# Performance work log

Hardware: AMD Instinct MI355X
Metric: run time of the kernel (lower is better)

The kernel has to match this reference:

```python
"""Hybrid bidirectional encoder trunk: 4 interleaved layers (HGRN2 -> 2-D neighbourhood attention -> MLA -> HGRN2).

Each layer: x += 0.5*SwiGLU(RMSNorm(x)); x += Mixer_(i mod 3)(RMSNorm(x)); x += 0.5*SwiGLU(RMSNorm(x)).
Input x: (BATCH, SEQ, D_MODEL) float32. Output: (BATCH, SEQ, D_MODEL).
"""
import jax, jax.numpy as jnp
from jax import lax
import numpy as np

D_MODEL = 1024
BATCH = 8
SEQ = 4096
DEPTH = 4

N_MIXERS = 3
GRID_W = 64
D_FF = 2816
NORM_EPS = 1e-6
HG_HEADS = 8
HG_DK = D_MODEL // HG_HEADS
HG_DV = D_MODEL // HG_HEADS
HG_CHUNK = 16
NA_HEADS = 16
NA_HEAD_DIM = D_MODEL // NA_HEADS
NA_WIN_R = 8
NA_WIN_C = 16
MLA_HEADS = 16
MLA_Q_LORA = 768
MLA_KV_LORA = 256
MLA_NOPE = 64
MLA_ROPE = 32
MLA_V = 64
ROPE_THETA = 10000.0
Q_BLOCK = 128
N_A = (DEPTH + 2) // 3
N_B = (DEPTH + 1) // 3
N_C = DEPTH // 3
NEG_INF = -1e30


def _rms_norm(x, g):
    xf = x.astype(jnp.float32)
    y = xf * lax.rsqrt(jnp.mean(xf * xf, axis=-1, keepdims=True) + NORM_EPS)
    return (y * g.astype(jnp.float32)).astype(x.dtype)


def _swiglu(x, w_gu, w_down):
    g, u = jnp.split(x @ w_gu, 2, axis=-1)
    return (jax.nn.silu(g) * u) @ w_down


def _rope(x, pos):
    half = x.shape[-1] // 2
    inv_freq = ROPE_THETA ** (-jnp.arange(half, dtype=jnp.float32) / half)
    ang = pos.astype(jnp.float32)[:, None] * inv_freq[None, :]
    cos = jnp.cos(ang)[:, None, :]
    sin = jnp.sin(ang)[:, None, :]
    xf = x.astype(jnp.float32)
    x1, x2 = xf[..., :half], xf[..., half:]
    return jnp.concatenate([x1 * cos - x2 * sin, x2 * cos + x1 * sin], axis=-1).astype(x.dtype)


def _gla_chunk_scan(q, k, v, logf):
    H, T, dk = q.shape
    dv = v.shape[-1]
    n = T // HG_CHUNK
    q = q.reshape(H, n, HG_CHUNK, dk)
    k = k.reshape(H, n, HG_CHUNK, dk)
    v = v.reshape(H, n, HG_CHUNK, dv)
    b = jnp.cumsum(logf.reshape(H, n, HG_CHUNK, dk), axis=2)
    tri = np.tril(np.ones((HG_CHUNK, HG_CHUNK), dtype=bool))[:, :, None]
    diff = b[:, :, :, None, :] - b[:, :, None, :, :]
    decay = jnp.where(tri, jnp.exp(jnp.where(tri, diff, 0.0)), 0.0)
    attn = jnp.einsum('hntd,hntsd,hnsd->hnts', q, decay, k)
    o_intra = jnp.einsum('hnts,hnsv->hntv', attn, v)
    b_last = b[:, :, -1, :]
    q_inter = q * jnp.exp(b)
    k_inter = k * jnp.exp(b_last[:, :, None, :] - b)
    chunk_kv = jnp.einsum('hncd,hncv->hndv', k_inter, v)

    def step(state, inp):
        q_c, dl, kv_c = inp
        o_c = jnp.einsum('hcd,hdv->hcv', q_c, state)
        state = jnp.exp(dl)[..., None] * state + kv_c
        return state, o_c

    s0 = jnp.zeros((H, dk, dv), q.dtype)
    _, o_inter = lax.scan(step, s0, (q_inter.transpose(1, 0, 2, 3), b_last.transpose(1, 0, 2), chunk_kv.transpose(1, 0, 2, 3)))
    o = o_intra + o_inter.transpose(1, 0, 2, 3)
    return o.reshape(H, T, dv)


def _hgrn2_mixer(h, w_in, g_norm, w_out, lb):
    B, T, _ = h.shape
    q, zf, zb, i, g = jnp.split(h @ w_in, 5, axis=-1)

    def to_heads(t, d):
        return t.reshape(B, T, HG_HEADS, d).transpose(0, 2, 1, 3).astype(jnp.float32)

    lbh = lb.astype(jnp.float32).reshape(HG_HEADS, 1, HG_DK)
    log_lb = jnp.log(lbh)
    log_1m_lb = jnp.log1p(-lbh)

    def forget(z):
        logf = jnp.logaddexp(log_lb, log_1m_lb + jax.nn.log_sigmoid(to_heads(z, HG_DK)))
        return 1.0 - jnp.exp(logf), logf

    k_f, logf_f = forget(zf)
    k_b, logf_b = forget(zb)
    qh = to_heads(q, HG_DK) * (HG_DK ** -0.5)
    vh = to_heads(i, HG_DV)

    def per_seq(a):
        q_s, kf_s, lf_s, kb_s, lbw_s, v_s = a
        fwd = _gla_chunk_scan(q_s, kf_s, v_s, lf_s)
        bwd = _gla_chunk_scan(q_s[:, ::-1], kb_s[:, ::-1], v_s[:, ::-1], lbw_s[:, ::-1])[:, ::-1]
        return fwd + bwd

    o = lax.map(per_seq, (qh, k_f, logf_f, k_b, logf_b, vh))
    o = o.transpose(0, 2, 1, 3)
    gh = g.reshape(B, T, HG_HEADS, HG_DV).astype(jnp.float32)
    o = _rms_norm(o, g_norm) * jax.nn.silu(gh)
    return o.reshape(B, T, D_MODEL).astype(h.dtype) @ w_out


def _na_mixer(h, w_in, q_norm, k_norm, rpb, w_out):
    B, T, _ = h.shape
    rows = T // GRID_W
    win_r = min(NA_WIN_R, rows)
    q, k, v = jnp.split(h @ w_in, 3, axis=-1)
    shp = (B, rows, GRID_W, NA_HEADS, NA_HEAD_DIM)
    q = _rms_norm(q.reshape(shp), q_norm)
    k = _rms_norm(k.reshape(shp), k_norm)
    v = v.reshape(shp)
    cols = np.arange(GRID_W)
    col_start = np.clip(cols - NA_WIN_C // 2, 0, GRID_W - NA_WIN_C)
    col_mask = (cols[None, :] >= col_start[:, None]) & (cols[None, :] < col_start[:, None] + NA_WIN_C)
    col_off = np.clip(cols[None, :] - cols[:, None] + NA_WIN_C - 1, 0, 2 * NA_WIN_C - 2)
    rpb_cols = rpb.astype(jnp.float32)[:, :, col_off]
    scale = NA_HEAD_DIM ** -0.5

    def attend_row(r):
        r0 = jnp.clip(r - win_r // 2, 0, rows - win_r)
        q_r = lax.dynamic_index_in_dim(q, r, axis=1, keepdims=False)
        k_blk = lax.dynamic_slice_in_dim(k, r0, win_r, axis=1)
        v_blk = lax.dynamic_slice_in_dim(v, r0, win_r, axis=1)
        s = jnp.einsum('bqhd,brkhd->bhqrk', q_r, k_blk).astype(jnp.float32) * scale
        row_off = r0 + jnp.arange(win_r) - r + NA_WIN_R - 1
        bias = jnp.take(rpb_cols, row_off, axis=1).transpose(0, 2, 1, 3)
        s = jnp.where(col_mask[:, None, :], s + bias, NEG_INF)
        p = jax.nn.softmax(s.reshape(B, NA_HEADS, GRID_W, win_r * GRID_W), axis=-1)
        p = p.reshape(B, NA_HEADS, GRID_W, win_r, GRID_W).astype(v.dtype)
        return jnp.einsum('bhqrk,brkhd->bqhd', p, v_blk)

    o = lax.map(attend_row, jnp.arange(rows))
    o = o.transpose(1, 0, 2, 3, 4).reshape(B, T, D_MODEL)
    return o @ w_out


def _dense_attention_blocks(q, k, v):
    B, T, H, dqk = q.shape
    n_blk = T // Q_BLOCK
    scale = dqk ** -0.5
    q_blocks = q.reshape(B, n_blk, Q_BLOCK, H, dqk).transpose(1, 0, 2, 3, 4)

    def attend(q_b):
        s = jnp.einsum('bqhd,bkhd->bhqk', q_b, k).astype(jnp.float32) * scale
        p = jax.nn.softmax(s, axis=-1).astype(v.dtype)
        return jnp.einsum('bhqk,bkhd->bqhd', p, v)

    o = lax.map(attend, q_blocks)
    return o.transpose(1, 0, 2, 3, 4).reshape(B, T, H * v.shape[-1])


def _mla_mixer(h, w_in, q_a_norm, w_uq, kv_a_norm, w_ukv, q_norm, k_norm, w_out):
    B, T, _ = h.shape
    c = h @ w_in
    c_q = c[..., :MLA_Q_LORA]
    c_kv = c[..., MLA_Q_LORA:MLA_Q_LORA + MLA_KV_LORA]
    k_rope = c[..., MLA_Q_LORA + MLA_KV_LORA:]
    q = (_rms_norm(c_q, q_a_norm) @ w_uq).reshape(B, T, MLA_HEADS, MLA_NOPE + MLA_ROPE)
    kv = (_rms_norm(c_kv, kv_a_norm) @ w_ukv).reshape(B, T, MLA_HEADS, MLA_NOPE + MLA_V)
    k_rope = jnp.broadcast_to(k_rope[:, :, None, :], (B, T, MLA_HEADS, MLA_ROPE))
    k = jnp.concatenate([kv[..., :MLA_NOPE], k_rope], axis=-1)
    v = kv[..., MLA_NOPE:]
    q = _rms_norm(q, q_norm)
    k = _rms_norm(k, k_norm)
    pos = jnp.arange(T)
    q = jnp.concatenate([q[..., :MLA_NOPE], _rope(q[..., MLA_NOPE:], pos)], axis=-1)
    k = jnp.concatenate([k[..., :MLA_NOPE], _rope(k[..., MLA_NOPE:], pos)], axis=-1)
    return _dense_attention_blocks(q, k, v) @ w_out


def setup_inputs(seed: int = 0) -> dict:
    key = jax.random.key(seed)
    ks = iter(jax.random.split(key, 32))

    def nrm(shape, scale):
        return jax.random.normal(next(ks), shape, jnp.float32) * scale

    def gain(shape):
        return 1.0 + nrm(shape, 0.02)

    D = D_MODEL
    qk_dim = MLA_NOPE + MLA_ROPE
    return {
        'x': nrm((BATCH, SEQ, D), 1.0),
        'ffn1_norm': gain((DEPTH, D)),
        'ffn1_w_gu': nrm((DEPTH, D, 2 * D_FF), D ** -0.5),
        'ffn1_w_down': nrm((DEPTH, D_FF, D), D_FF ** -0.5),
        'mix_norm': gain((DEPTH, D)),
        'ffn2_norm': gain((DEPTH, D)),
        'ffn2_w_gu': nrm((DEPTH, D, 2 * D_FF), D ** -0.5),
        'ffn2_w_down': nrm((DEPTH, D_FF, D), D_FF ** -0.5),
        'hg_lb_logits': nrm((DEPTH, HG_HEADS * HG_DK), 0.5),
        'hg_w_in': nrm((N_A, D, 5 * D), D ** -0.5),
        'hg_g_norm': gain((N_A, HG_DV)),
        'hg_w_out': nrm((N_A, D, D), D ** -0.5),
        'na_w_in': nrm((N_B, D, 3 * D), D ** -0.5),
        'na_q_norm': gain((N_B, NA_HEAD_DIM)),
        'na_k_norm': gain((N_B, NA_HEAD_DIM)),
        'na_rpb': nrm((N_B, NA_HEADS, 2 * NA_WIN_R - 1, 2 * NA_WIN_C - 1), 0.2),
        'na_w_out': nrm((N_B, D, D), D ** -0.5),
        'mla_w_in': nrm((N_C, D, MLA_Q_LORA + MLA_KV_LORA + MLA_ROPE), D ** -0.5),
        'mla_q_a_norm': gain((N_C, MLA_Q_LORA)),
        'mla_w_uq': nrm((N_C, MLA_Q_LORA, MLA_HEADS * qk_dim), MLA_Q_LORA ** -0.5),
        'mla_kv_a_norm': gain((N_C, MLA_KV_LORA)),
        'mla_w_ukv': nrm((N_C, MLA_KV_LORA, MLA_HEADS * (MLA_NOPE + MLA_V)), MLA_KV_LORA ** -0.5),
        'mla_q_norm': gain((N_C, qk_dim)),
        'mla_k_norm': gain((N_C, qk_dim)),
        'mla_w_out': nrm((N_C, MLA_HEADS * MLA_V, D), (MLA_HEADS * MLA_V) ** -0.5),
    }


def reference(x, ffn1_norm, ffn1_w_gu, ffn1_w_down, mix_norm, ffn2_norm, ffn2_w_gu, ffn2_w_down,
              hg_lb_logits, hg_w_in, hg_g_norm, hg_w_out,
              na_w_in, na_q_norm, na_k_norm, na_rpb, na_w_out,
              mla_w_in, mla_q_a_norm, mla_w_uq, mla_kv_a_norm, mla_w_ukv, mla_q_norm, mla_k_norm, mla_w_out):
    gam = jnp.cumsum(jax.nn.softmax(hg_lb_logits.astype(jnp.float32), axis=0), axis=0)
    lb_all = gam - gam[0:1]
    ia = ib = ic = 0
    for layer in range(DEPTH):
        x = x + 0.5 * _swiglu(_rms_norm(x, ffn1_norm[layer]), ffn1_w_gu[layer], ffn1_w_down[layer])
        h = _rms_norm(x, mix_norm[layer])
        kind = layer % N_MIXERS
        if kind == 0:
            y = _hgrn2_mixer(h, hg_w_in[ia], hg_g_norm[ia], hg_w_out[ia], lb_all[layer])
            ia += 1
        elif kind == 1:
            y = _na_mixer(h, na_w_in[ib], na_q_norm[ib], na_k_norm[ib], na_rpb[ib], na_w_out[ib])
            ib += 1
        else:
            y = _mla_mixer(h, mla_w_in[ic], mla_q_a_norm[ic], mla_w_uq[ic], mla_kv_a_norm[ic], mla_w_ukv[ic],
                           mla_q_norm[ic], mla_k_norm[ic], mla_w_out[ic])
            ic += 1
        x = x + y
        x = x + 0.5 * _swiglu(_rms_norm(x, ffn2_norm[layer]), ffn2_w_gu[layer], ffn2_w_down[layer])
    return x
```

## Files before the change

### kernel.hip

```cpp
#include <hip/hip_runtime.h>
#include <hip/hip_cooperative_groups.h>
#include <cstdio>
#include <cstdint>
namespace cg = cooperative_groups;

#ifndef MULTI_LAUNCH
#define MULTI_LAUNCH 0
#endif

typedef unsigned short u16;
typedef unsigned int u32;
using bf16x8 = __attribute__((ext_vector_type(8))) short;
using bf16x4 = __attribute__((ext_vector_type(4))) short;
using f32x4 = __attribute__((ext_vector_type(4))) float;
using u32x2 = __attribute__((ext_vector_type(2))) unsigned int;
using u32x4 = __attribute__((ext_vector_type(4))) unsigned int;

#define DI __device__ __forceinline__
#define MFMA32(a, b, c) __builtin_amdgcn_mfma_f32_16x16x32_bf16((a), (b), (c), 0, 0, 0)

constexpr int MTOK = 32768;
constexpr float EPS = 1e-6f;
constexpr float LOG2E = 1.4426950408889634f;

constexpr size_t MiB = 1048576;
constexpr size_t OFF_WGU1 = 0;
constexpr size_t OFF_WDN1 = 11534336;
constexpr size_t OFF_WGU2 = 17301504;
constexpr size_t OFF_WDN2 = 28835840;
constexpr size_t OFF_WMIX = 34603008;
constexpr size_t OFF_TAB = 47185920;
constexpr size_t OFF_BAR = OFF_TAB + 786432;
constexpr size_t OFF_H = 46 * MiB;
constexpr size_t OFF_R = 110 * MiB;
constexpr size_t WS_NEED = 500 * MiB;

struct Params {
  const float* x; const float* ffn1_norm; const float* ffn1_w_gu; const float* ffn1_w_down;
  const float* mix_norm; const float* ffn2_norm; const float* ffn2_w_gu; const float* ffn2_w_down;
  const float* hg_lb_logits; const float* hg_w_in; const float* hg_g_norm; const float* hg_w_out;
  const float* na_w_in; const float* na_q_norm; const float* na_k_norm; const float* na_rpb; const float* na_w_out;
  const float* mla_w_in; const float* mla_q_a_norm; const float* mla_w_uq; const float* mla_kv_a_norm; const float* mla_w_ukv;
  const float* mla_q_norm; const float* mla_k_norm; const float* mla_w_out;
  float* X; char* ws; int lo; int hi;
};

DI u32 f2bf(float x) { u32 u = __float_as_uint(x); u += 0x7fffu + ((u >> 16) & 1u); return u >> 16; }
typedef __bf16 bf16v2 __attribute__((ext_vector_type(2)));
typedef float f32v2 __attribute__((ext_vector_type(2)));
DI u32 pack2(float a, float b) { f32v2 v = {a, b}; bf16v2 r = __builtin_convertvector(v, bf16v2); return __builtin_bit_cast(u32, r); }
DI float bflo(u32 w) { return __uint_as_float(w << 16); }
DI float bfhi(u32 w) { return __uint_as_float(w & 0xffff0000u); }
DI float bfget(const u32x4& v, int e) { u32 w = v[e >> 1]; return (e & 1) ? bfhi(w) : bflo(w); }
DI u32x2 pack4(const f32x4& v) { u32x2 r; r[0] = pack2(v[0], v[1]); r[1] = pack2(v[2], v[3]); return r; }
DI bf16x8 pack8(const f32x4& a, const f32x4& b) {
  u32x4 r; r[0] = pack2(a[0], a[1]); r[1] = pack2(a[2], a[3]); r[2] = pack2(b[0], b[1]); r[3] = pack2(b[2], b[3]);
  return __builtin_bit_cast(bf16x8, r);
}
DI bf16x8 cat4(const bf16x4& lo, const bf16x4& hi) { return __builtin_shufflevector(lo, hi, 0, 1, 2, 3, 4, 5, 6, 7); }
DI float wave_sum(float v) {
#pragma unroll
  for (int o = 32; o > 0; o >>= 1) v += __shfl_xor(v, o);
  return v;
}
DI float sigmoidf_(float z) { return 1.f / (1.f + __expf(-z)); }
DI float siluf_(float z) { return z / (1.f + __expf(-z)); }
DI int otid() { int t = threadIdx.x; asm volatile("" : "+v"(t)); return t; }
DI f32x4 zero4() { f32x4 z = {0.f, 0.f, 0.f, 0.f}; return z; }

DI void init_tables(const Params& p) {
  float* LB = (float*)(p.ws + OFF_TAB); float* RC = LB + 4096; float* RS = RC + 65536;
  const int gt = blockIdx.x * 256 + otid(), gs = gridDim.x * 256;
  for (int c = gt; c < 1024; c += gs) {
    float l0 = p.hg_lb_logits[c], l1 = p.hg_lb_logits[1024 + c], l2 = p.hg_lb_logits[2048 + c], l3 = p.hg_lb_logits[3072 + c];
    float mx = fmaxf(fmaxf(l0, l1), fmaxf(l2, l3));
    float e0 = expf(l0 - mx), e1 = expf(l1 - mx), e2 = expf(l2 - mx), e3 = expf(l3 - mx);
    float inv = 1.f / (e0 + e1 + e2 + e3);
    LB[c] = 0.f; LB[1024 + c] = e1 * inv; LB[2048 + c] = (e1 + e2) * inv; LB[3072 + c] = (e1 + e2 + e3) * inv;
  }
  for (int i = gt; i < 65536; i += gs) {
    int t = i >> 4, j = i & 15;
    float inv = exp2f(-(float)j * (13.287712379549449f / 16.f));
    float ang = (float)t * inv;
    double a = (double)ang;
    double k = rint(a * 0.15915494309189535);
    float r = (float)(a - k * 6.283185307179586);
    RC[i] = __cosf(r); RS[i] = __sinf(r);
  }
}

DI void cvt_tiles(const float* __restrict__ src, u16* __restrict__ dst, int K, int N, int Nd, int mode, char* smem) {
  float* tile = (float*)smem;
  const int tk = K >> 6, tn = Nd >> 6, tid = otid();
  for (int t = blockIdx.x; t < tk * tn; t += gridDim.x) {
    const int k0 = (t % tk) << 6, n0 = (t / tk) << 6;
    {
      const int nl = tid & 63, kq = tid >> 6;
      const int nd = n0 + nl;
      int col = nd;
      if (mode == 1) { int a = nd >> 5, r = nd & 31; col = a * 16 + (r & 15) + ((r >= 16) ? 2816 : 0); }
      const bool ok = col < N;
#pragma unroll
      for (int i = 0; i < 16; ++i) {
        int kl = kq + 4 * i;
        tile[kl * 65 + nl] = ok ? src[(size_t)(k0 + kl) * N + col] : 0.f;
      }
    }
    __syncthreads();
    {
      const int kp = (tid & 31) * 2, nq = tid >> 5;
#pragma unroll
      for (int i = 0; i < 8; ++i) {
        int n = nq + 8 * i;
        *(u32*)(dst + (size_t)(n0 + n) * K + k0 + kp) = pack2(tile[kp * 65 + n], tile[(kp + 1) * 65 + n]);
      }
    }
    __syncthreads();
  }
}

DI void cvt_layer(const Params& p, int layer, char* smem) {
  const int kind = layer % 3, mi = layer / 3;
  char* ws = p.ws;
  for (int task = 0; task < 8; ++task) {
    const float* src = nullptr; size_t off = 0; int K = 0, N = 0, Nd = 0, mode = 0;
    if (task == 0) { src = p.ffn1_w_gu + (size_t)layer * 1024 * 5632; off = OFF_WGU1; K = 1024; N = 5632; Nd = 5632; mode = 1; }
    else if (task == 1) { src = p.ffn1_w_down + (size_t)layer * 2816 * 1024; off = OFF_WDN1; K = 2816; N = 1024; Nd = 1024; }
    else if (task == 2) { src = p.ffn2_w_gu + (size_t)layer * 1024 * 5632; off = OFF_WGU2; K = 1024; N = 5632; Nd = 5632; mode = 1; }
    else if (task == 3) { src = p.ffn2_w_down + (size_t)layer * 2816 * 1024; off = OFF_WDN2; K = 2816; N = 1024; Nd = 1024; }
    else if (kind == 0) {
      if (task == 4) { src = p.hg_w_in + (size_t)mi * 1024 * 5120; off = OFF_WMIX; K = 1024; N = 5120; Nd = 5120; }
      else if (task == 5) { src = p.hg_w_out + (size_t)mi * 1024 * 1024; off = OFF_WMIX + 10485760; K = 1024; N = 1024; Nd = 1024; }
    } else if (kind == 1) {
      if (task == 4) { src = p.na_w_in + (size_t)mi * 1024 * 3072; off = OFF_WMIX; K = 1024; N = 3072; Nd = 3072; }
      else if (task == 5) { src = p.na_w_out + (size_t)mi * 1024 * 1024; off = OFF_WMIX + 6291456; K = 1024; N = 1024; Nd = 1024; }
    } else {
      if (task == 4) { src = p.mla_w_in + (size_t)mi * 1024 * 1056; off = OFF_WMIX; K = 1024; N = 1056; Nd = 1152; }
      else if (task == 5) { src = p.mla_w_uq + (size_t)mi * 768 * 1536; off = OFF_WMIX + 2359296; K = 768; N = 1536; Nd = 1536; }
      else if (task == 6) { src = p.mla_w_ukv + (size_t)mi * 256 * 2048; off = OFF_WMIX + 4718592; K = 256; N = 2048; Nd = 2048; }
      else if (task == 7) { src = p.mla_w_out + (size_t)mi * 1024 * 1024; off = OFF_WMIX + 5767168; K = 1024; N = 1024; Nd = 1024; }
    }
    if (src) cvt_tiles(src, (u16*)(ws + off), K, N, Nd, mode, smem);
  }
}

DI void norm_phase(const float* __restrict__ src, const float* __restrict__ gain, u16* __restrict__ dst, float* copy_dst, int rows) {
  const int lane = otid() & 63, wid = otid() >> 6;
  f32x4 g[4];
#pragma unroll
  for (int i = 0; i < 4; ++i) g[i] = *(const f32x4*)(gain + i * 256 + lane * 4);
  const int stride = gridDim.x * 4;
  for (int row = blockIdx.x * 4 + wid; row < rows; row += stride * 4) {
    f32x4 v[4][4];
#pragma unroll
    for (int j = 0; j < 4; ++j) {
      const int rj = row + j * stride;
      if (rj < rows) {
#pragma unroll
        for (int i = 0; i < 4; ++i) v[j][i] = *(const f32x4*)(src + (size_t)rj * 1024 + i * 256 + lane * 4);
      }
    }
#pragma unroll
    for (int j = 0; j < 4; ++j) {
      const int rj = row + j * stride;
      if (rj < rows) {
        float ss = 0.f;
#pragma unroll
        for (int i = 0; i < 4; ++i) ss += v[j][i][0] * v[j][i][0] + v[j][i][1] * v[j][i][1] + v[j][i][2] * v[j][i][2] + v[j][i][3] * v[j][i][3];
        ss = wave_sum(ss);
        const float rstd = rsqrtf(ss * (1.f / 1024.f) + EPS);
#pragma unroll
        for (int i = 0; i < 4; ++i) {
          f32x4 y = v[j][i] * rstd * g[i];
          *(u32x2*)(dst + (size_t)rj * 1024 + i * 256 + lane * 4) = pack4(y);
          if (copy_dst) *(f32x4*)(copy_dst + (size_t)rj * 1024 + i * 256 + lane * 4) = v[j][i];
        }
      }
    }
  }
}

#define GLDS16(gp, lp) __builtin_amdgcn_global_load_lds((const unsigned*)(gp), (unsigned*)(lp), 16, 0, 0)

constexpr int G_STAGE = 24576, G_WOFF = 16384, G_NS = 3, G_MT = 8;

template <class Epi>
DI void gemm_phase(const u16* __restrict__ A, int lda, const u16* __restrict__ W, int K, int Mrows, int Ncols, const Epi& epi, char* smem) {
  const int mtn = Mrows >> 8, ntn = Ncols >> 7;
  const int ntiles = mtn * ntn, nk = K >> 5;
  constexpr int GM = 16;
  const int bid = blockIdx.x, gsz = gridDim.x;
  const int my_tiles = bid < ntiles ? (ntiles - bid + gsz - 1) / gsz : 0;
  const int total = my_tiles * nk;
  if (total > 0) {
    const int tid = otid(), lane = tid & 63, wid = tid >> 6;
    const int wm = wid >> 1, wn = wid & 1, fr = lane & 15, fq = lane >> 4;
    f32x4 acc[4][G_MT];
#pragma unroll
    for (int i = 0; i < 4; ++i)
#pragma unroll
      for (int j = 0; j < G_MT; ++j) acc[i][j] = zero4();
    const int lrow = tid >> 2, lc = (tid & 3) ^ ((tid >> 4) & 3);
    char* sdst = smem + tid * 16;
    const int ro = (fq ^ (fr >> 2)) * 16;
    const char* sa_rd = smem + (wm * 128 + fr) * 64 + ro;
    const char* sw_rd = smem + G_WOFF + (wn * 64 + fr) * 64 + ro;
    int ij = 0, ik = 0;
    const u16 *ga, *gw;
    {
      const int tile = bid, group = tile / (GM * ntn), rem = tile % (GM * ntn);
      const int mt = group * GM + (rem % GM), nt = rem / GM;
      ga = A + ((size_t)mt * 256 + lrow) * lda + lc * 8; gw = W + ((size_t)nt * 128 + lrow) * K + lc * 8;
    }
    __builtin_amdgcn_s_barrier();
    asm volatile("" ::: "memory");
#define G_ISSUE(SLOT) do { \
      const int k0_ = ik << 5; char* sd_ = sdst + (SLOT) * G_STAGE; \
      _Pragma("unroll") for (int i = 0; i < 4; ++i) GLDS16(ga + (size_t)(64 * i) * lda + k0_, sd_ + i * 4096); \
      _Pragma("unroll") for (int i = 0; i < 2; ++i) GLDS16(gw + (size_t)(64 * i) * K + k0_, sd_ + G_WOFF + i * 4096); \
      if (++ik == nk) { ik = 0; ++ij; if (ij < my_tiles) { \
        const int tile = bid + ij * gsz, group = tile / (GM * ntn), rem = tile % (GM * ntn); \
        const int mt = group * GM + (rem % GM), nt = rem / GM; \
        ga = A + ((size_t)mt * 256 + lrow) * lda + lc * 8; gw = W + ((size_t)nt * 128 + lrow) * K + lc * 8; } } } while (0)
    G_ISSUE(0);
    if (total > 1) G_ISSUE(1);
    int slot = 0, ck = 0, cj = 0;
    for (int step = 0; step < total; ++step) {
      if (step + 1 < total) asm volatile("s_waitcnt vmcnt(6)" ::: "memory");
      else asm volatile("s_waitcnt vmcnt(0)" ::: "memory");
      __builtin_amdgcn_s_barrier();
      asm volatile("" ::: "memory");
      if (step + 2 < total) {
        int is = slot + 2; if (is >= G_NS) is -= G_NS;
        G_ISSUE(is);
      }
      const int cur = slot * G_STAGE;
      bf16x8 af[G_MT], wf[4];
#pragma unroll
      for (int i = 0; i < 4; ++i) wf[i] = *(const bf16x8*)(sw_rd + cur + i * 1024);
#pragma unroll
      for (int i = 0; i < 4; ++i) af[i] = *(const bf16x8*)(sa_rd + cur + i * 1024);
      __builtin_amdgcn_sched_barrier(0);
      acc[0][0] = MFMA32(wf[0], af[0], acc[0][0]);
      __builtin_amdgcn_sched_barrier(0);
#pragma unroll
      for (int i = 4; i < G_MT; ++i) af[i] = *(const bf16x8*)(sa_rd + cur + i * 1024);
      __builtin_amdgcn_sched_barrier(0);
#pragma unroll
      for (int mt = 0; mt < 4; ++mt)
#pragma unroll
        for (int nt = 0; nt < 4; ++nt) if (mt + nt > 0) acc[nt][mt] = MFMA32(wf[nt], af[mt], acc[nt][mt]);
      __builtin_amdgcn_sched_barrier(0);
#pragma unroll
      for (int mt = 4; mt < G_MT; ++mt)
#pragma unroll
        for (int nt = 0; nt < 4; ++nt) acc[nt][mt] = MFMA32(wf[nt], af[mt], acc[nt][mt]);
      if (++slot == G_NS) slot = 0;
      if (++ck == nk) {
        const int tile = bid + cj * gsz, group = tile / (GM * ntn), rem = tile % (GM * ntn);
        const int mt = group * GM + (rem % GM), nt = rem / GM;
        epi(acc, mt * 256 + wm * 128, nt * 128 + wn * 64, fr, fq);
#pragma unroll
        for (int i = 0; i < 4; ++i)
#pragma unroll
          for (int j = 0; j < G_MT; ++j) acc[i][j] = zero4();
        ck = 0; ++cj;
      }
    }
#undef G_ISSUE
  }
  __syncthreads();
}

struct EpiSwiglu {
  u16* act;
  DI void operator()(f32x4 (&acc)[4][G_MT], int mb, int nb, int fr, int fq) const {
#pragma unroll
    for (int mt = 0; mt < G_MT; ++mt) {
      const int m = mb + mt * 16 + fr;
#pragma unroll
      for (int np = 0; np < 2; ++np) {
        const f32x4 g = acc[2 * np][mt], u = acc[2 * np + 1][mt];
        f32x4 r;
#pragma unroll
        for (int j = 0; j < 4; ++j) r[j] = siluf_(g[j]) * u[j];
        const int jc = (nb >> 1) + np * 16 + fq * 4;
        *(u32x2*)(act + (size_t)m * 2816 + jc) = pack4(r);
      }
    }
  }
};

struct EpiResid {
  float* X; float scale;
  DI void operator()(f32x4 (&acc)[4][G_MT], int mb, int nb, int fr, int fq) const {
#pragma unroll
    for (int mt = 0; mt < G_MT; ++mt) {
      const int m = mb + mt * 16 + fr;
#pragma unroll
      for (int nt = 0; nt < 4; ++nt) {
        f32x4* ptr = (f32x4*)(X + (size_t)m * 1024 + nb + nt * 16 + fq * 4);
        f32x4 v = *ptr;
        v += acc[nt][mt] * scale;
        *ptr = v;
      }
    }
  }
};

struct EpiStore {
  u16* out; int ldo; int nmax;
  DI void operator()(f32x4 (&acc)[4][G_MT], int mb, int nb, int fr, int fq) const {
#pragma unroll
    for (int mt = 0; mt < G_MT; ++mt) {
      const int m = mb + mt * 16 + fr;
#pragma unroll
      for (int nt = 0; nt < 4; ++nt) {
        const int n = nb + nt * 16 + fq * 4;
        if (n < nmax) *(u32x2*)(out + (size_t)m * ldo + n) = pack4(acc[nt][mt]);
      }
    }
  }
};

struct EpiHgIn {
  u16 *Q, *LFf, *LFb, *V, *G; const float* lb;
  DI void operator()(f32x4 (&acc)[4][G_MT], int mb, int nb, int fr, int fq) const {
    const int seg = nb >> 10, c0 = nb & 1023;
    u16* dst = seg == 0 ? Q : seg == 1 ? LFf : seg == 2 ? LFb : seg == 3 ? V : G;
#pragma unroll
    for (int mt = 0; mt < G_MT; ++mt) {
      const int m = mb + mt * 16 + fr;
#pragma unroll
      for (int nt = 0; nt < 4; ++nt) {
        const int c = c0 + nt * 16 + fq * 4;
        f32x4 a = acc[nt][mt], r;
        if (seg == 0) r = a * 0.08838834764831845f;
        else if (seg == 3) r = a;
        else if (seg == 4) {
#pragma unroll
          for (int j = 0; j < 4; ++j) r[j] = siluf_(a[j]);
        } else {
          const f32x4 l4 = *(const f32x4*)(lb + c);
#pragma unroll
          for (int j = 0; j < 4; ++j) {
            float z = fminf(fmaxf(a[j], -30.f), 30.f);
            float f = l4[j] + (1.f - l4[j]) * sigmoidf_(z);
            r[j] = __logf(f);
          }
        }
        *(u32x2*)(dst + (size_t)m * 1024 + c) = pack4(r);
      }
    }
  }
};

struct EpiNaIn {
  u16 *Q, *K, *VT; const float *qn, *kn;
  DI void operator()(f32x4 (&acc)[4][G_MT], int mb, int nb, int fr, int fq) const {
    const int seg = nb >> 10, h = (nb & 1023) >> 6;
    if (seg < 2) {
      u16* dst = seg == 0 ? Q : K;
      const float* gn = seg == 0 ? qn : kn;
      const float sc = seg == 0 ? 0.125f * LOG2E : 1.f;
#pragma unroll
      for (int mt = 0; mt < G_MT; ++mt) {
        const int m = mb + mt * 16 + fr;
        float ss = 0.f;
#pragma unroll
        for (int nt = 0; nt < 4; ++nt)
#pragma unroll
          for (int j = 0; j < 4; ++j) ss += acc[nt][mt][j] * acc[nt][mt][j];
        ss += __shfl_xor(ss, 16); ss += __shfl_xor(ss, 32);
        const float rstd = rsqrtf(ss * (1.f / 64.f) + EPS) * sc;
#pragma unroll
        for (int nt = 0; nt < 4; ++nt) {
          const int d = nt * 16 + fq * 4;
          const f32x4 g4 = *(const f32x4*)(gn + d);
          f32x4 r = acc[nt][mt] * rstd * g4;
          *(u32x2*)(dst + (size_t)m * 1024 + h * 64 + d) = pack4(r);
        }
      }
    } else {
#pragma unroll
      for (int mt = 0; mt < G_MT; ++mt) {
        const int m = mb + mt * 16 + fr;
        const int b = m >> 12, t = m & 4095;
#pragma unroll
        for (int nt = 0; nt < 4; ++nt)
#pragma unroll
          for (int j = 0; j < 4; ++j) {
            const int d = nt * 16 + fq * 4 + j;
            VT[((size_t)((b * 16 + h) * 64 + d)) * 4096 + t] = (u16)f2bf(acc[nt][mt][j]);
          }
      }
    }
  }
};

struct HgBufs {
  u16 *Q, *LFf, *LFb, *V, *G, *QIf, *QIb, *KITf, *KITb, *VTc, *OI, *OF, *OB, *Y;
  float *DECf, *DECb;
};

DI void hg_prep_phase(const HgBufs& hb, char* smem) {
  u32x4 rq, rf, rb, rv;
  {
    const int item0 = blockIdx.x, tid0 = otid();
    if (item0 < 8192) {
      const size_t g0 = ((size_t)(item0 >> 11) * 4096 + ((item0 >> 3) & 255) * 16 + (tid0 >> 4)) * 1024 + (item0 & 7) * 128 + (tid0 & 15) * 8;
      rq = *(const u32x4*)(hb.Q + g0); rf = *(const u32x4*)(hb.LFf + g0); rb = *(const u32x4*)(hb.LFb + g0); rv = *(const u32x4*)(hb.V + g0);
    }
  }
  for (int item = blockIdx.x; item < 8192; item += gridDim.x) {
  const int h = item & 7, n = (item >> 3) & 255, b = item >> 11;
  float* sq = (float*)smem; float* sbf = sq + 2112; float* sbb = sbf + 2112; float* skf = sbb + 2112;
  float* skb = skf + 2112; float* sv = skb + 2112; float* sP = sv + 2112; float* sA = sP + 5120;
  const int tid = otid();
  const int row = tid >> 4, c8 = (tid & 15) * 8;
  const size_t tok0 = (size_t)b * 4096 + n * 16;
  const size_t gidx = (tok0 + row) * 1024 + h * 128 + c8;
  {
#pragma unroll
    for (int e = 0; e < 8; ++e) {
      const int o = row * 132 + c8 + e;
      const float lf = bfget(rf, e), lb_ = bfget(rb, e);
      sq[o] = bfget(rq, e); sbf[o] = lf; sbb[o] = lb_;
      skf[o] = 1.f - __expf(lf); skb[o] = 1.f - __expf(lb_); sv[o] = bfget(rv, e);
    }
  }
  {
    const int nx = item + gridDim.x;
    if (nx < 8192) {
      const size_t g1 = ((size_t)(nx >> 11) * 4096 + ((nx >> 3) & 255) * 16 + row) * 1024 + (nx & 7) * 128 + c8;
      rq = *(const u32x4*)(hb.Q + g1); rf = *(const u32x4*)(hb.LFf + g1); rb = *(const u32x4*)(hb.LFb + g1); rv = *(const u32x4*)(hb.V + g1);
    }
  }
  __syncthreads();
  if (tid < 128) {
    const int d = tid; float a = 0.f;
#pragma unroll
    for (int t = 0; t < 16; ++t) { a += sbf[t * 132 + d]; sbf[t * 132 + d] = a; }
    hb.DECf[((size_t)b * 256 + n) * 1024 + h * 128 + d] = __expf(a);
  } else {
    const int d = tid - 128; float a = 0.f;
#pragma unroll
    for (int t = 15; t >= 0; --t) { a += sbb[t * 132 + d]; sbb[t * 132 + d] = a; }
    hb.DECb[((size_t)b * 256 + n) * 1024 + h * 128 + d] = __expf(a);
  }
  __syncthreads();
  {
    u32x4 of, ob;
#pragma unroll
    for (int e2 = 0; e2 < 4; ++e2) {
      const int o = row * 132 + c8 + 2 * e2;
      const float q0 = sq[o], q1 = sq[o + 1];
      of[e2] = pack2(q0 * __expf(sbf[o]), q1 * __expf(sbf[o + 1]));
      ob[e2] = pack2(q0 * __expf(sbb[o]), q1 * __expf(sbb[o + 1]));
    }
    *(u32x4*)(hb.QIf + gidx) = of; *(u32x4*)(hb.QIb + gidx) = ob;
  }
  {
    const int d = tid >> 1, t8 = (tid & 1) * 8;
    const float blf = sbf[15 * 132 + d], blb = sbb[d];
    u32x4 kf, kb, vv;
#pragma unroll
    for (int e2 = 0; e2 < 4; ++e2) {
      const int o0 = (t8 + 2 * e2) * 132 + d, o1 = o0 + 132;
      kf[e2] = pack2(skf[o0] * __expf(blf - sbf[o0]), skf[o1] * __expf(blf - sbf[o1]));
      kb[e2] = pack2(skb[o0] * __expf(blb - sbb[o0]), skb[o1] * __expf(blb - sbb[o1]));
      vv[e2] = pack2(sv[o0], sv[o1]);
    }
    const size_t cidx = (((size_t)(b * 8 + h) * 256 + n) * 128 + d) * 16 + t8;
    *(u32x4*)(hb.KITf + cidx) = kf; *(u32x4*)(hb.KITb + cidx) = kb; *(u32x4*)(hb.VTc + cidx) = vv;
  }
  {
    const int s = tid >> 4, dg = tid & 15, d0 = dg * 8, sw0 = (tid >> 6) * 4;
    float w[8];
    {
      const f32x4 a = *(const f32x4*)(skf + s * 132 + d0), b2 = *(const f32x4*)(skf + s * 132 + d0 + 4);
#pragma unroll
      for (int e = 0; e < 4; ++e) { w[e] = a[e]; w[4 + e] = b2[e]; }
    }
    float pdiag = 0.f;
    for (int t = sw0; t < 16; ++t) {
      if (t > s) {
        const f32x4 a = *(const f32x4*)(skf + t * 132 + d0), b2 = *(const f32x4*)(skf + t * 132 + d0 + 4);
#pragma unroll
        for (int e = 0; e < 4; ++e) { w[e] *= (1.f - a[e]); w[4 + e] *= (1.f - b2[e]); }
      }
      const f32x4 q0 = *(const f32x4*)(sq + t * 132 + d0), q1 = *(const f32x4*)(sq + t * 132 + d0 + 4);
      float part = 0.f;
#pragma unroll
      for (int e = 0; e < 4; ++e) part += q0[e] * w[e] + q1[e] * w[4 + e];
      if (t == s) pdiag = part;
      else if (t > s) sP[(t * 16 + s) * 20 + dg] = part;
    }
    {
      const f32x4 a = *(const f32x4*)(skb + s * 132 + d0), b2 = *(const f32x4*)(skb + s * 132 + d0 + 4);
#pragma unroll
      for (int e = 0; e < 4; ++e) { w[e] = a[e]; w[4 + e] = b2[e]; }
    }
    for (int t = sw0 + 3; t >= 0; --t) {
      if (t < s) {
        const f32x4 a = *(const f32x4*)(skb + t * 132 + d0), b2 = *(const f32x4*)(skb + t * 132 + d0 + 4);
#pragma unroll
        for (int e = 0; e < 4; ++e) { w[e] *= (1.f - a[e]); w[4 + e] *= (1.f - b2[e]); }
      }
      const f32x4 q0 = *(const f32x4*)(sq + t * 132 + d0), q1 = *(const f32x4*)(sq + t * 132 + d0 + 4);
      float part = 0.f;
#pragma unroll
      for (int e = 0; e < 4; ++e) part += q0[e] * w[e] + q1[e] * w[4 + e];
      if (t == s) sP[(s * 16 + s) * 20 + dg] = pdiag + part;
      else if (t < s) sP[(t * 16 + s) * 20 + dg] = part;
    }
  }
  __syncthreads();
  {
    const int t = tid >> 4, s = tid & 15;
    const float* pp = sP + (t * 16 + s) * 20;
    const f32x4 p0 = *(const f32x4*)pp, p1 = *(const f32x4*)(pp + 4), p2 = *(const f32x4*)(pp + 8), p3 = *(const f32x4*)(pp + 12);
    const f32x4 ps = (p0 + p1) + (p2 + p3);
    sA[t * 17 + s] = (ps[0] + ps[1]) + (ps[2] + ps[3]);
  }
  __syncthreads();
  {
    float o[8];
#pragma unroll
    for (int e = 0; e < 8; ++e) o[e] = 0.f;
#pragma unroll
    for (int s = 0; s < 16; ++s) {
      const float a = sA[row * 17 + s];
      const f32x4 v0 = *(const f32x4*)(sv + s * 132 + c8), v1 = *(const f32x4*)(sv + s * 132 + c8 + 4);
#pragma unroll
      for (int e = 0; e < 4; ++e) { o[e] += a * v0[e]; o[4 + e] += a * v1[e]; }
    }
    u32x4 r; r[0] = pack2(o[0], o[1]); r[1] = pack2(o[2], o[3]); r[2] = pack2(o[4], o[5]); r[3] = pack2(o[6], o[7]);
    *(u32x4*)(hb.OI + gidx) = r;
  }
  __syncthreads();
  }
}

constexpr int SC_NS = 6, SC_STAGE = 12288;
DI void scan_issue(char* smem, int slot, const u16* QI, const u16* KIT, const u16* VTc, const float* DEC, int b, int h, int vg, int n, int tid) {
  char* st = smem + slot * SC_STAGE + tid * 16;
  const size_t tok0 = (size_t)b * 4096 + n * 16;
  const int row = tid >> 4, lc = (tid & 15) ^ row;
  GLDS16(QI + (tok0 + row) * 1024 + h * 128 + lc * 8, st);
  const size_t cb = ((size_t)(b * 8 + h) * 256 + n) * 2048;
  GLDS16(KIT + cb + tid * 8, st + 4096);
  const float* dp = DEC + ((size_t)b * 256 + n) * 1024 + h * 128;
  const void* g3 = tid < 128 ? (const void*)(VTc + cb + vg * 1024 + tid * 8) : (const void*)(dp + ((tid - 128) & 31) * 4);
  GLDS16(g3, st + 8192);
}

struct ScanRegs { bf16x8 qa[4]; bf16x8 ka[8]; bf16x8 vb; };

DI void scan_read(ScanRegs& r, const char* st, int wid, int fr, int fq) {
#pragma unroll
  for (int ks = 0; ks < 4; ++ks) {
    const int l0 = 4 * ks + (fq >> 1), l1 = l0 + 2;
    const bf16x4 lo = *(const bf16x4*)(st + fr * 256 + ((l0 ^ fr) * 16) + (fq & 1) * 8);
    const bf16x4 hi = *(const bf16x4*)(st + fr * 256 + ((l1 ^ fr) * 16) + (fq & 1) * 8);
    r.qa[ks] = cat4(lo, hi);
  }
  r.vb = *(const bf16x8*)(st + 8192 + (wid * 16 + fr) * 32 + (fq & 1) * 16);
#pragma unroll
  for (int dt = 0; dt < 8; ++dt) r.ka[dt] = *(const bf16x8*)(st + 4096 + (dt * 16 + fr) * 32 + (fq & 1) * 16);
}

DI void scan_compute(f32x4 (&S)[8], ScanRegs& r, const f32x4 (&dc)[8], u16* op, int fq) {
  const bf16x8 z8 = {0, 0, 0, 0, 0, 0, 0, 0};
  if (fq >= 2) r.vb = z8;
  f32x4 o0 = zero4(), o1 = zero4();
  o0 = MFMA32(r.qa[0], pack8(S[0], S[1]), o0);
  o1 = MFMA32(r.qa[1], pack8(S[2], S[3]), o1);
  o0 = MFMA32(r.qa[2], pack8(S[4], S[5]), o0);
  o1 = MFMA32(r.qa[3], pack8(S[6], S[7]), o1);
#pragma unroll
  for (int dt = 0; dt < 8; ++dt) {
    if (fq >= 2) r.ka[dt] = z8;
    S[dt] = S[dt] * dc[dt];
    S[dt] = MFMA32(r.ka[dt], r.vb, S[dt]);
  }
  const f32x4 o = o0 + o1;
  const u32 w0 = pack2(o[0], o[1]), w1 = pack2(o[2], o[3]);
  asm volatile("global_store_short %0, %1, off" :: "v"(op), "v"(w0) : "memory");
  asm volatile("global_store_short_d16_hi %0, %1, off" :: "v"(op + 1024), "v"(w0) : "memory");
  asm volatile("global_store_short %0, %1, off" :: "v"(op + 2048), "v"(w1) : "memory");
  asm volatile("global_store_short_d16_hi %0, %1, off" :: "v"(op + 3072), "v"(w1) : "memory");
}

DI void hg_scan_phase(const HgBufs& hb, char* smem) {
  const int tid = otid(), lane = tid & 63, wid = tid >> 6, fr = lane & 15, fq = lane >> 4;
  for (int item = blockIdx.x; item < 128; item += gridDim.x) {
    const int vg = item & 1, dir = (item >> 1) & 1, h = (item >> 2) & 7, b = item >> 5;
    const u16* QI = dir ? hb.QIb : hb.QIf; const u16* KIT = dir ? hb.KITb : hb.KITf;
    const float* DEC = dir ? hb.DECb : hb.DECf; u16* Oout = dir ? hb.OB : hb.OF;
    const int vs = vg * 4 + wid;
    u16* obase = Oout + ((size_t)b * 4096 + fq * 4) * 1024 + h * 128 + vs * 16 + fr;
    f32x4 S[8];
#pragma unroll
    for (int i = 0; i < 8; ++i) S[i] = zero4();
#pragma unroll
    for (int s = 0; s < SC_NS - 1; ++s) scan_issue(smem, s, QI, KIT, hb.VTc, DEC, b, h, vg, dir ? 255 - s : s, tid);
    asm volatile("s_waitcnt vmcnt(12)" ::: "memory");
    __builtin_amdgcn_s_barrier();
    asm volatile("" ::: "memory");
    ScanRegs ra, rb;
    scan_read(ra, smem, wid, fr, fq);
    int slot = 0;
#define SCAN_STEP(STEP, CUR, NXT) do { \
      const int step_ = (STEP); \
      if (step_ < 4) asm volatile("s_waitcnt vmcnt(9) lgkmcnt(0)" ::: "memory"); \
      else asm volatile("s_waitcnt vmcnt(25) lgkmcnt(0)" ::: "memory"); \
      __builtin_amdgcn_s_barrier(); \
      asm volatile("" ::: "memory"); \
      { const int ns_ = min(step_ + SC_NS - 1, 255); \
        int is_ = slot + SC_NS - 1; if (is_ >= SC_NS) is_ -= SC_NS; \
        scan_issue(smem, is_, QI, KIT, hb.VTc, DEC, b, h, vg, dir ? 255 - ns_ : ns_, tid); } \
      f32x4 dc_[8]; \
      { const char* st_ = smem + slot * SC_STAGE + 8192 + 2048 + fq * 16; \
        _Pragma("unroll") for (int dt = 0; dt < 8; ++dt) dc_[dt] = *(const f32x4*)(st_ + dt * 64); } \
      int nslot_ = slot + 1; if (nslot_ == SC_NS) nslot_ = 0; \
      if (step_ + 1 < 256) scan_read(NXT, smem + nslot_ * SC_STAGE, wid, fr, fq); \
      { const int n_ = dir ? 255 - step_ : step_; \
        scan_compute(S, CUR, dc_, obase + (size_t)n_ * 16 * 1024, fq); } \
      slot = nslot_; } while (0)
    for (int step = 0; step < 256; step += 2) {
      SCAN_STEP(step, ra, rb);
      SCAN_STEP(step + 1, rb, ra);
    }
#undef SCAN_STEP
    asm volatile("s_waitcnt vmcnt(0)" ::: "memory");
    __syncthreads();
  }
}

DI void hg_combine_phase(const HgBufs& hb, const float* __restrict__ gnorm, int rows) {
  const int lane = otid() & 63, wid = otid() >> 6;
  const int h = lane >> 3, c16 = (lane & 7) * 16;
  const int stride = gridDim.x * 4;
  f32x4 gn[4];
#pragma unroll
  for (int i = 0; i < 4; ++i) gn[i] = *(const f32x4*)(gnorm + c16 + i * 4);
  for (int row = blockIdx.x * 4 + wid; row < rows; row += stride * 2) {
    u32x4 ra[2][2], rf[2][2], rb[2][2], rg[2][2];
#pragma unroll
    for (int j = 0; j < 2; ++j) {
      const int rj = row + j * stride;
      if (rj < rows) {
        const size_t g = (size_t)rj * 1024 + h * 128 + c16;
#pragma unroll
        for (int half = 0; half < 2; ++half) {
          ra[j][half] = *(const u32x4*)(hb.OI + g + half * 8); rf[j][half] = *(const u32x4*)(hb.OF + g + half * 8);
          rb[j][half] = *(const u32x4*)(hb.OB + g + half * 8); rg[j][half] = *(const u32x4*)(hb.G + g + half * 8);
        }
      }
    }
#pragma unroll
    for (int j = 0; j < 2; ++j) {
      const int rj = row + j * stride;
      if (rj < rows) {
        const size_t g = (size_t)rj * 1024 + h * 128 + c16;
        float o[16]; float ss = 0.f;
#pragma unroll
        for (int half = 0; half < 2; ++half)
#pragma unroll
          for (int e = 0; e < 8; ++e) { float v = bfget(ra[j][half], e) + bfget(rf[j][half], e) + bfget(rb[j][half], e); o[half * 8 + e] = v; ss += v * v; }
        ss += __shfl_xor(ss, 1); ss += __shfl_xor(ss, 2); ss += __shfl_xor(ss, 4);
        const float rstd = rsqrtf(ss * (1.f / 128.f) + EPS);
#pragma unroll
        for (int half = 0; half < 2; ++half) {
          u32x4 r;
#pragma unroll
          for (int e2 = 0; e2 < 4; ++e2) {
            const int e = half * 8 + 2 * e2;
            r[e2] = pack2(o[e] * rstd * gn[e >> 2][e & 3] * bfget(rg[j][half], 2 * e2), o[e + 1] * rstd * gn[(e + 1) >> 2][(e + 1) & 3] * bfget(rg[j][half], 2 * e2 + 1));
          }
          *(u32x4*)(hb.Y + g + half * 8) = r;
        }
      }
    }
  }
}

DI void na_attn_item(const u16* __restrict__ Q, const u16* __restrict__ K, const u16* __restrict__ VT, const float* __restrict__ rpb, u16* __restrict__ O, int item, int fr, int fq) {
  const int qt = item & 3, h = (item >> 2) & 15, r = (item >> 6) & 63, b = item >> 12;
  const int r0 = min(max(r - 4, 0), 56);
  const int cw0 = qt == 0 ? 0 : qt == 1 ? 8 : qt == 2 ? 24 : 32;
  const size_t tokq = (size_t)b * 4096 + r * 64 + qt * 16 + fr;
  bf16x8 qf[2];
#pragma unroll
  for (int ks = 0; ks < 2; ++ks) qf[ks] = *(const bf16x8*)(Q + tokq * 1024 + h * 64 + ks * 32 + fq * 8);
  f32x4 s[8][2];
#pragma unroll
  for (int kr = 0; kr < 8; ++kr)
#pragma unroll
    for (int hf = 0; hf < 2; ++hf) {
      const size_t tokk = (size_t)b * 4096 + (r0 + kr) * 64 + cw0 + hf * 16 + fr;
      const bf16x8 k0 = *(const bf16x8*)(K + tokk * 1024 + h * 64 + fq * 8);
      const bf16x8 k1 = *(const bf16x8*)(K + tokk * 1024 + h * 64 + 32 + fq * 8);
      f32x4 a = MFMA32(k0, qf[0], zero4());
      s[kr][hf] = MFMA32(k1, qf[1], a);
    }
  const int qc = qt * 16 + fr;
  const int cs = min(max(qc - 8, 0), 48);
  float mx = -1e30f;
#pragma unroll
  for (int kr = 0; kr < 8; ++kr) {
    const float* rp = rpb + (h * 15 + (r0 + kr - r + 7)) * 31;
#pragma unroll
    for (int hf = 0; hf < 2; ++hf)
#pragma unroll
      for (int j = 0; j < 4; ++j) {
        const int kc = cw0 + hf * 16 + fq * 4 + j;
        const bool valid = (kc >= cs) && (kc < cs + 16);
        const int ci = min(max(kc - qc + 15, 0), 30);
        const float v = valid ? s[kr][hf][j] + rp[ci] * LOG2E : -1e30f;
        s[kr][hf][j] = v; mx = fmaxf(mx, v);
      }
  }
  mx = fmaxf(mx, __shfl_xor(mx, 16)); mx = fmaxf(mx, __shfl_xor(mx, 32));
  float l = 0.f;
#pragma unroll
  for (int kr = 0; kr < 8; ++kr)
#pragma unroll
    for (int hf = 0; hf < 2; ++hf)
#pragma unroll
      for (int j = 0; j < 4; ++j) { const float pv = __builtin_amdgcn_exp2f(s[kr][hf][j] - mx); s[kr][hf][j] = pv; l += pv; }
  l += __shfl_xor(l, 16); l += __shfl_xor(l, 32);
  f32x4 o[4];
#pragma unroll
  for (int dt = 0; dt < 4; ++dt) o[dt] = zero4();
#pragma unroll
  for (int kr = 0; kr < 8; ++kr) {
    const bf16x8 pp = pack8(s[kr][0], s[kr][1]);
#pragma unroll
    for (int dt = 0; dt < 4; ++dt) {
      const u16* vp = VT + ((size_t)((b * 16 + h) * 64 + dt * 16 + fr)) * 4096 + (r0 + kr) * 64 + cw0 + fq * 4;
      const bf16x8 vf = cat4(*(const bf16x4*)vp, *(const bf16x4*)(vp + 16));
      o[dt] = MFMA32(vf, pp, o[dt]);
    }
  }
  const float inv = 1.f / l;
#pragma unroll
  for (int dt = 0; dt < 4; ++dt) *(u32x2*)(O + tokq * 1024 + h * 64 + dt * 16 + fq * 4) = pack4(o[dt] * inv);
}

DI void mla_norm_phase(const u16* __restrict__ CRAW, const float* __restrict__ gq, const float* __restrict__ gkv, u16* __restrict__ CQN, u16* __restrict__ CKVN, float* __restrict__ KROPE) {
  const int lane = otid() & 63, wid = otid() >> 6;
  for (int row = blockIdx.x * 4 + wid; row < MTOK; row += gridDim.x * 4) {
    const u16* c = CRAW + (size_t)row * 1056;
    f32x4 v[3]; float ss = 0.f;
#pragma unroll
    for (int i = 0; i < 3; ++i) {
      const u32x2 w = *(const u32x2*)(c + i * 256 + lane * 4);
      v[i][0] = bflo(w[0]); v[i][1] = bfhi(w[0]); v[i][2] = bflo(w[1]); v[i][3] = bfhi(w[1]);
      ss += v[i][0] * v[i][0] + v[i][1] * v[i][1] + v[i][2] * v[i][2] + v[i][3] * v[i][3];
    }
    ss = wave_sum(ss);
    const float rq = rsqrtf(ss * (1.f / 768.f) + EPS);
#pragma unroll
    for (int i = 0; i < 3; ++i) {
      const f32x4 g4 = *(const f32x4*)(gq + i * 256 + lane * 4);
      *(u32x2*)(CQN + (size_t)row * 768 + i * 256 + lane * 4) = pack4(v[i] * rq * g4);
    }
    {
      const u32x2 w = *(const u32x2*)(c + 768 + lane * 4);
      f32x4 k; k[0] = bflo(w[0]); k[1] = bfhi(w[0]); k[2] = bflo(w[1]); k[3] = bfhi(w[1]);
      float s2 = wave_sum(k[0] * k[0] + k[1] * k[1] + k[2] * k[2] + k[3] * k[3]);
      const float rk = rsqrtf(s2 * (1.f / 256.f) + EPS);
      const f32x4 g4 = *(const f32x4*)(gkv + lane * 4);
      *(u32x2*)(CKVN + (size_t)row * 256 + lane * 4) = pack4(k * rk * g4);
    }
    if (lane < 8) {
      const u32x2 w = *(const u32x2*)(c + 1024 + lane * 4);
      f32x4 k; k[0] = bflo(w[0]); k[1] = bfhi(w[0]); k[2] = bflo(w[1]); k[3] = bfhi(w[1]);
      *(f32x4*)(KROPE + (size_t)row * 32 + lane * 4) = k;
    }
  }
}

DI void mla_prep_phase(u16* __restrict__ Q, const u16* __restrict__ KVRAW, const float* __restrict__ KROPE, u16* __restrict__ Kout,
                       const float* __restrict__ gq, const float* __restrict__ gk, const float* __restrict__ RC, const float* __restrict__ RS) {
  const int lane = otid() & 63, wid = otid() >> 6;
  const int h = lane >> 2, sub = lane & 3;
  const float QS = 0.10206207261596577f * LOG2E;
  for (int m = blockIdx.x * 4 + wid; m < MTOK; m += gridDim.x * 4) {
    const int t = m & 4095;
    const f32x4 cs = *(const f32x4*)(RC + t * 16 + sub * 4), sn = *(const f32x4*)(RS + t * 16 + sub * 4);
#pragma unroll
    for (int which = 0; which < 2; ++which) {
      float nope[16]; f32x4 ra, rb;
      u16* dstp = (which == 0 ? Q : Kout) + (size_t)m * 1536 + h * 96;
      const float* gn = which == 0 ? gq : gk;
      if (which == 0) {
        const u32x4 w0 = *(const u32x4*)(dstp + sub * 16), w1 = *(const u32x4*)(dstp + sub * 16 + 8);
#pragma unroll
        for (int e = 0; e < 8; ++e) { nope[e] = bfget(w0, e); nope[8 + e] = bfget(w1, e); }
        const u32x2 a2 = *(const u32x2*)(dstp + 64 + sub * 4), b2 = *(const u32x2*)(dstp + 80 + sub * 4);
        ra[0] = bflo(a2[0]); ra[1] = bfhi(a2[0]); ra[2] = bflo(a2[1]); ra[3] = bfhi(a2[1]);
        rb[0] = bflo(b2[0]); rb[1] = bfhi(b2[0]); rb[2] = bflo(b2[1]); rb[3] = bfhi(b2[1]);
      } else {
        const u16* kp = KVRAW + (size_t)m * 2048 + h * 128 + sub * 16;
        const u32x4 w0 = *(const u32x4*)kp, w1 = *(const u32x4*)(kp + 8);
#pragma unroll
        for (int e = 0; e < 8; ++e) { nope[e] = bfget(w0, e); nope[8 + e] = bfget(w1, e); }
        ra = *(const f32x4*)(KROPE + (size_t)m * 32 + sub * 4);
        rb = *(const f32x4*)(KROPE + (size_t)m * 32 + 16 + sub * 4);
      }
      float ss = 0.f;
#pragma unroll
      for (int e = 0; e < 16; ++e) ss += nope[e] * nope[e];
#pragma unroll
      for (int e = 0; e < 4; ++e) ss += ra[e] * ra[e] + rb[e] * rb[e];
      ss += __shfl_xor(ss, 1); ss += __shfl_xor(ss, 2);
      const float rstd = rsqrtf(ss * (1.f / 96.f) + EPS) * (which == 0 ? QS : 1.f);
      u32x4 o0, o1;
#pragma unroll
      for (int e2 = 0; e2 < 4; ++e2) {
        o0[e2] = pack2(nope[2 * e2] * rstd * gn[sub * 16 + 2 * e2], nope[2 * e2 + 1] * rstd * gn[sub * 16 + 2 * e2 + 1]);
        o1[e2] = pack2(nope[8 + 2 * e2] * rstd * gn[sub * 16 + 8 + 2 * e2], nope[9 + 2 * e2] * rstd * gn[sub * 16 + 9 + 2 * e2]);
      }
      f32x4 oa, ob;
#pragma unroll
      for (int e = 0; e < 4; ++e) {
        const float a = ra[e] * rstd * gn[64 + sub * 4 + e], bq = rb[e] * rstd * gn[80 + sub * 4 + e];
        oa[e] = a * cs[e] - bq * sn[e];
        ob[e] = bq * cs[e] + a * sn[e];
      }
      *(u32x4*)(dstp + sub * 16) = o0; *(u32x4*)(dstp + sub * 16 + 8) = o1;
      *(u32x2*)(dstp + 64 + sub * 4) = pack4(oa); *(u32x2*)(dstp + 80 + sub * 4) = pack4(ob);
    }
  }
}

DI void mla_vt_phase(const u16* __restrict__ KVRAW, u16* __restrict__ VT, char* smem) {
  u16* tile = (u16*)smem;
  const int tid = otid();
  for (int item = blockIdx.x; item < 8192; item += gridDim.x) {
    const int tt = item & 63, bh = item >> 6, b = bh >> 4, h = bh & 15;
    {
      const int row = tid >> 2, part = tid & 3;
      const u16* src = KVRAW + ((size_t)b * 4096 + tt * 64 + row) * 2048 + h * 128 + 64 + part * 16;
      const u32x4 w0 = *(const u32x4*)src, w1 = *(const u32x4*)(src + 8);
      u32* d32 = (u32*)(tile + row * 66 + part * 16);
#pragma unroll
      for (int e = 0; e < 4; ++e) { d32[e] = w0[e]; d32[4 + e] = w1[e]; }
    }
    __syncthreads();
    {
      const int d = tid >> 2, tp = (tid & 3) * 16;
      u32x4 o0, o1;
#pragma unroll
      for (int e2 = 0; e2 < 4; ++e2) {
        o0[e2] = (u32)tile[(tp + 2 * e2) * 66 + d] | ((u32)tile[(tp + 2 * e2 + 1) * 66 + d] << 16);
        o1[e2] = (u32)tile[(tp + 8 + 2 * e2) * 66 + d] | ((u32)tile[(tp + 9 + 2 * e2) * 66 + d] << 16);
      }
      u16* dst = VT + ((size_t)(bh * 64 + d)) * 4096 + tt * 64 + tp;
      *(u32x4*)dst = o0; *(u32x4*)(dst + 8) = o1;
    }
    __syncthreads();
  }
}

constexpr int FA_KROW = 208, FA_VROW = 144, FA_KT = 64 * FA_KROW, FA_BUF = FA_KT + 64 * FA_VROW;
DI void mla_attn_item(const u16* __restrict__ Q, const u16* __restrict__ Kb, const u16* __restrict__ VT, u16* __restrict__ O, int item, char* smem) {
  const int qb = item & 15, bh = item >> 4, b = bh >> 4, h = bh & 15;
  const int tid = otid(), lane = tid & 63, wid = tid >> 6, fr = lane & 15, fq = lane >> 4;
  bf16x8 qf[4][3];
#pragma unroll
  for (int qt = 0; qt < 4; ++qt) {
    const size_t tq = (size_t)b * 4096 + qb * 256 + wid * 64 + qt * 16 + fr;
#pragma unroll
    for (int ks = 0; ks < 3; ++ks) qf[qt][ks] = *(const bf16x8*)(Q + tq * 1536 + h * 96 + ks * 32 + fq * 8);
  }
  f32x4 o[4][4];
#pragma unroll
  for (int i = 0; i < 4; ++i)
#pragma unroll
    for (int j = 0; j < 4; ++j) o[i][j] = zero4();
  float mrun[4] = {-1e30f, -1e30f, -1e30f, -1e30f}, lrun[4] = {0.f, 0.f, 0.f, 0.f};
  const u16* kg[3]; int ks_off[3];
#pragma unroll
  for (int i = 0; i < 3; ++i) {
    const int c = tid + 256 * i, row = c / 12, kc = c % 12;
    kg[i] = Kb + ((size_t)b * 4096 + row) * 1536 + h * 96 + kc * 8;
    ks_off[i] = row * FA_KROW + kc * 16;
  }
  const u16* vg[2]; int vs_off[2];
#pragma unroll
  for (int i = 0; i < 2; ++i) {
    const int c = tid + 256 * i, d = c >> 3, kc = c & 7;
    vg[i] = VT + ((size_t)(bh * 64 + d)) * 4096 + kc * 8;
    vs_off[i] = FA_KT + d * FA_VROW + kc * 16;
  }
  u32x4 rk[3], rv[2];
#pragma unroll
  for (int i = 0; i < 3; ++i) rk[i] = *(const u32x4*)(kg[i]);
#pragma unroll
  for (int i = 0; i < 2; ++i) rv[i] = *(const u32x4*)(vg[i]);
#pragma unroll
  for (int i = 0; i < 3; ++i) *(u32x4*)(smem + ks_off[i]) = rk[i];
#pragma unroll
  for (int i = 0; i < 2; ++i) *(u32x4*)(smem + vs_off[i]) = rv[i];
#pragma unroll
  for (int qt = 0; qt < 4; ++qt)
#pragma unroll
    for (int ks = 0; ks < 3; ++ks) asm volatile("" :: "v"(qf[qt][ks]));
  __syncthreads();
  for (int kt = 0; kt < 64; ++kt) {
    const int cur = (kt & 1) * FA_BUF, nxt = FA_BUF - cur;
    if (kt + 1 < 64) {
      const size_t key0 = (size_t)(kt + 1) * 64;
#pragma unroll
      for (int i = 0; i < 3; ++i) rk[i] = *(const u32x4*)(kg[i] + key0 * 1536);
#pragma unroll
      for (int i = 0; i < 2; ++i) rv[i] = *(const u32x4*)(vg[i] + key0);
    }
#pragma unroll
    for (int kh = 0; kh < 2; ++kh) {
      f32x4 s[2][4];
#pragma unroll
      for (int kl = 0; kl < 2; ++kl) {
#pragma unroll
        for (int qt = 0; qt < 4; ++qt) s[kl][qt] = zero4();
#pragma unroll
        for (int ks = 0; ks < 3; ++ks) {
          const bf16x8 kf = *(const bf16x8*)(smem + cur + ((kh * 2 + kl) * 16 + fr) * FA_KROW + ks * 64 + fq * 16);
#pragma unroll
          for (int qt = 0; qt < 4; ++qt) s[kl][qt] = MFMA32(kf, qf[qt][ks], s[kl][qt]);
        }
      }
      bf16x8 pp[4];
      {
        float lm[4]; bool need = false;
#pragma unroll
        for (int qt = 0; qt < 4; ++qt) {
          const float m0 = fmaxf(fmaxf(s[0][qt][0], s[0][qt][1]), fmaxf(s[0][qt][2], s[0][qt][3]));
          const float m1 = fmaxf(fmaxf(s[1][qt][0], s[1][qt][1]), fmaxf(s[1][qt][2], s[1][qt][3]));
          lm[qt] = fmaxf(m0, m1);
          need = need || (lm[qt] > mrun[qt] + 8.f);
        }
        if (__any(need)) {
#pragma unroll
          for (int qt = 0; qt < 4; ++qt) {
            float mx = lm[qt];
            mx = fmaxf(mx, __shfl_xor(mx, 16)); mx = fmaxf(mx, __shfl_xor(mx, 32));
            const float mnew = fmaxf(mrun[qt], mx);
            const float alpha = __builtin_amdgcn_exp2f(mrun[qt] - mnew);
            mrun[qt] = mnew;
            lrun[qt] *= alpha;
#pragma unroll
            for (int dt = 0; dt < 4; ++dt) o[dt][qt] = o[dt][qt] * alpha;
          }
        }
#pragma unroll
        for (int qt = 0; qt < 4; ++qt) {
          const float mr = mrun[qt];
          float ps = 0.f;
#pragma unroll
          for (int kl = 0; kl < 2; ++kl)
#pragma unroll
            for (int j = 0; j < 4; ++j) { const float pv = __builtin_amdgcn_exp2f(s[kl][qt][j] - mr); s[kl][qt][j] = pv; ps += pv; }
          lrun[qt] += ps;
          pp[qt] = pack8(s[0][qt], s[1][qt]);
        }
      }
#pragma unroll
      for (int dt = 0; dt < 4; ++dt) {
        const char* vp = smem + cur + FA_KT + (dt * 16 + fr) * FA_VROW + (kh * 32 + fq * 4) * 2;
        const bf16x8 vf = cat4(*(const bf16x4*)vp, *(const bf16x4*)(vp + 32));
#pragma unroll
        for (int qt = 0; qt < 4; ++qt) o[dt][qt] = MFMA32(vf, pp[qt], o[dt][qt]);
      }
    }
    if (kt + 1 < 64) {
#pragma unroll
      for (int i = 0; i < 3; ++i) *(u32x4*)(smem + nxt + ks_off[i]) = rk[i];
#pragma unroll
      for (int i = 0; i < 2; ++i) *(u32x4*)(smem + nxt + vs_off[i]) = rv[i];
    }
    __syncthreads();
  }
#pragma unroll
  for (int qt = 0; qt < 4; ++qt) {
    float l = lrun[qt];
    l += __shfl_xor(l, 16); l += __shfl_xor(l, 32);
    const float inv = 1.f / l;
    const size_t tq = (size_t)b * 4096 + qb * 256 + wid * 64 + qt * 16 + fr;
#pragma unroll
    for (int dt = 0; dt < 4; ++dt) *(u32x2*)(O + tq * 1024 + h * 64 + dt * 16 + fq * 4) = pack4(o[dt][qt] * inv);
  }
}

#define XB_TMO      128
#define XB_XCNT(j)  (256  + 64 * (j))
#define XB_XSUB(j)  (1280 + 64 * (j))
#define XB_XGEN(j)  (2304 + 64 * (j))
#define XB_TOP      3328
#define XB_TOPGEN   3392
#define XCD_BAR_WORDS 3456
#define XB_SPIN_CAP (1u << 22)
DI unsigned xb_ld(unsigned* p) { return __hip_atomic_load(p, __ATOMIC_RELAXED, __HIP_MEMORY_SCOPE_AGENT); }
DI unsigned xb_add(unsigned* p, unsigned v) { return __hip_atomic_fetch_add(p, v, __ATOMIC_RELAXED, __HIP_MEMORY_SCOPE_AGENT); }
DI unsigned xb_xcc_id() { return (unsigned)__builtin_amdgcn_s_getreg((3 << 11) | 20) & 0xFu; }
#define XB_SPIN(cond, bar) do { unsigned _sp = 0; while (cond) { __builtin_amdgcn_s_sleep(1); \
    if ((++_sp & 255u) == 0u) { if (xb_ld(&(bar)[XB_TMO])) break; if (_sp > XB_SPIN_CAP) { atomicAdd(&(bar)[XB_TMO], 1u); break; } } } } while (0)

DI void xcd_barrier_complete(unsigned* bar, unsigned x, unsigned& nloc, unsigned& nx) {
  const unsigned G = gridDim.x;
  unsigned sum, cnt, mine, sp = 0u;
  for (;;) {
    sum = 0u; cnt = 0u; mine = 0u;
#pragma unroll
    for (unsigned j = 0; j < 16; ++j) { const unsigned c = xb_ld(&bar[XB_XCNT(j)]); sum += c; cnt += (c > 0u) ? 1u : 0u; mine = (j == x) ? c : mine; }
    if (sum == G) break;
    __builtin_amdgcn_s_sleep(1);
    if ((++sp & 255u) == 0u) { if (xb_ld(&bar[XB_TMO])) break; if (sp > XB_SPIN_CAP) { atomicAdd(&bar[XB_TMO], 1u); break; } }
  }
  nloc = mine > 0u ? mine : 1u; nx = cnt > 0u ? cnt : 1u;
}

DI void xcd_barrier(unsigned* bar, volatile unsigned* st) {
  asm volatile("s_waitcnt vmcnt(0)" ::: "memory");
  __syncthreads();
  if (threadIdx.x == 0) {
    __builtin_amdgcn_s_waitcnt(0);
    const unsigned x = xb_xcc_id();
    unsigned nloc = st[0], nx = st[1];
    if (nloc == 0u) { xcd_barrier_complete(bar, x, nloc, nx); st[0] = nloc; st[1] = nx; }
    const unsigned old = xb_add(&bar[XB_XSUB(x)], 1u);
    const unsigned gen = old / nloc;
    if (old + 1u == (gen + 1u) * nloc) {
      __builtin_amdgcn_fence(__ATOMIC_RELEASE, "agent");
      asm volatile("s_waitcnt vmcnt(0)" ::: "memory");
      const unsigned og = xb_add(&bar[XB_TOP], 1u);
      const unsigned tg = og / nx;
      if (og + 1u == (tg + 1u) * nx) xb_add(&bar[XB_TOPGEN], 1u);
      else XB_SPIN(xb_ld(&bar[XB_TOPGEN]) == tg, bar);
      __builtin_amdgcn_fence(__ATOMIC_ACQUIRE, "agent");
      xb_add(&bar[XB_XGEN(x)], 1u);
      asm volatile("s_waitcnt vmcnt(0)" ::: "memory");
    } else {
      XB_SPIN(xb_ld(&bar[XB_XGEN(x)]) == gen, bar);
      __builtin_amdgcn_fence(__ATOMIC_ACQUIRE, "agent");
      asm volatile("s_waitcnt vmcnt(0)" ::: "memory");
    }
  }
  __syncthreads();
}

#ifndef ENMASK
#define ENMASK 0xffffffffu
#endif
#define EN(i) ((ENMASK >> (i)) & 1u)
#ifndef DUPMASK
#define DUPMASK 0u
#endif
#define DUP(i) ((DUPMASK >> (i)) & 1u)
#ifndef BAR2
#define BAR2 0
#endif
#define PHASE_BEGIN(i) if (EN(i) && pc >= p.lo && pc < p.hi) for (int rep_ = 0; rep_ < 1 + (int)DUP(i); ++rep_) {
#define PHASE_END } { if (pc >= p.lo && pc + 1 < p.hi) { if (pc == p.lo) grid.sync(); else { xcd_barrier(bar, st); if (BAR2) xcd_barrier(bar, st); } } ++pc; }

__global__ void __launch_bounds__(256, 2) mega(Params p) {
  __shared__ __attribute__((aligned(16))) char smem[73728 + 16];
  cg::grid_group grid = cg::this_grid();
  int pc = 0;
  char* ws = p.ws;
  unsigned* bar = (unsigned*)(ws + OFF_BAR);
  volatile unsigned* st = (volatile unsigned*)(smem + 73728);
  if (threadIdx.x == 0) { st[0] = 0u; st[1] = 0u; (void)xb_add(&bar[XB_XCNT(xb_xcc_id())], 1u); }
  __syncthreads();
  u16* H = (u16*)(ws + OFF_H);
  char* R = ws + OFF_R;
  const float* LB = (const float*)(ws + OFF_TAB);
  const float* RC = LB + 4096; const float* RS = RC + 65536;
  for (int layer = 0; layer < 4; ++layer) {
    const int kind = layer % 3, mi = layer / 3;
    for (int stage = 0; stage < 3; ++stage) {
      if (stage != 1) {
        const float* ng = (stage == 0 ? p.ffn1_norm : p.ffn2_norm) + layer * 1024;
        const u16* wgu = (const u16*)(ws + (stage == 0 ? OFF_WGU1 : OFF_WGU2));
        const u16* wdn = (const u16*)(ws + (stage == 0 ? OFF_WDN1 : OFF_WDN2));
        u16* ACT = (u16*)R;
        PHASE_BEGIN(0)
          const bool first = (layer == 0 && stage == 0);
          if (stage == 0) { if (layer == 0) init_tables(p); cvt_layer(p, layer, smem); }
          norm_phase(first ? p.x : p.X, ng, H, first ? p.X : nullptr, MTOK);
        PHASE_END
        PHASE_BEGIN(1)
          gemm_phase(H, 1024, wgu, 1024, MTOK, 5632, EpiSwiglu{ACT}, smem);
        PHASE_END
        PHASE_BEGIN(2)
          gemm_phase(ACT, 2816, wdn, 2816, MTOK, 1024, EpiResid{p.X, 0.5f}, smem);
        PHASE_END
      } else {
        PHASE_BEGIN(3)
          norm_phase(p.X, p.mix_norm + layer * 1024, H, nullptr, MTOK);
        PHASE_END
        if (kind == 0) {
          constexpr size_t SZ = 32 * MiB;
          HgBufs hb;
          hb.Q = (u16*)(R + 0 * SZ); hb.LFf = (u16*)(R + 1 * SZ); hb.LFb = (u16*)(R + 2 * SZ); hb.V = (u16*)(R + 3 * SZ); hb.G = (u16*)(R + 4 * SZ);
          hb.QIf = (u16*)(R + 5 * SZ); hb.QIb = (u16*)(R + 6 * SZ); hb.KITf = (u16*)(R + 7 * SZ); hb.KITb = (u16*)(R + 8 * SZ);
          hb.VTc = (u16*)(R + 9 * SZ); hb.OI = (u16*)(R + 10 * SZ); hb.OF = hb.Q; hb.OB = hb.LFf; hb.Y = hb.LFb;
          hb.DECf = (float*)(R + 11 * SZ); hb.DECb = (float*)(R + 11 * SZ + 4 * MiB);
          const u16* w_in = (const u16*)(ws + OFF_WMIX); const u16* w_out = (const u16*)(ws + OFF_WMIX + 10485760);
          for (int half = 0; half < 2; ++half) {
            PHASE_BEGIN(4)
              gemm_phase(H + (size_t)half * 16384 * 1024, 1024, w_in, 1024, 16384, 5120, EpiHgIn{hb.Q, hb.LFf, hb.LFb, hb.V, hb.G, LB + layer * 1024}, smem);
            PHASE_END
            PHASE_BEGIN(5)
              hg_prep_phase(hb, smem);
            PHASE_END
            PHASE_BEGIN(6)
              hg_scan_phase(hb, smem);
            PHASE_END
            PHASE_BEGIN(7)
              hg_combine_phase(hb, p.hg_g_norm + mi * 128, 16384);
            PHASE_END
            PHASE_BEGIN(8)
              gemm_phase(hb.Y, 1024, w_out, 1024, 16384, 1024, EpiResid{p.X + (size_t)half * 16384 * 1024, 1.0f}, smem);
            PHASE_END
          }
        } else if (kind == 1) {
          u16* Qn = (u16*)R; u16* Kn = (u16*)(R + 64 * MiB); u16* VT = (u16*)(R + 128 * MiB); u16* On = (u16*)(R + 192 * MiB);
          const u16* w_in = (const u16*)(ws + OFF_WMIX); const u16* w_out = (const u16*)(ws + OFF_WMIX + 6291456);
          PHASE_BEGIN(9)
            gemm_phase(H, 1024, w_in, 1024, MTOK, 3072, EpiNaIn{Qn, Kn, VT, p.na_q_norm + mi * 64, p.na_k_norm + mi * 64}, smem);
          PHASE_END
          PHASE_BEGIN(10)
            const int tid_ = otid(), lane = tid_ & 63, wid = tid_ >> 6, fr = lane & 15, fq = lane >> 4;
            for (int item = blockIdx.x * 4 + wid; item < 32768; item += gridDim.x * 4)
              na_attn_item(Qn, Kn, VT, p.na_rpb + (size_t)mi * 16 * 15 * 31, On, item, fr, fq);
          PHASE_END
          PHASE_BEGIN(11)
            gemm_phase(On, 1024, w_out, 1024, MTOK, 1024, EpiResid{p.X, 1.0f}, smem);
          PHASE_END
        } else {
          u16* VT = H;
          u16* CRAW = (u16*)R; u16* On = (u16*)R;
          u16* CQN = (u16*)(R + 66 * MiB); u16* CKVN = (u16*)(R + 114 * MiB); u16* Kk = (u16*)(R + 66 * MiB);
          float* KROPE = (float*)(R + 162 * MiB);
          u16* Qq = (u16*)(R + 166 * MiB); u16* KVRAW = (u16*)(R + 262 * MiB);
          const u16* w_in = (const u16*)(ws + OFF_WMIX); const u16* w_uq = (const u16*)(ws + OFF_WMIX + 2359296);
          const u16* w_ukv = (const u16*)(ws + OFF_WMIX + 4718592); const u16* w_out = (const u16*)(ws + OFF_WMIX + 5767168);
          PHASE_BEGIN(12)
            gemm_phase(H, 1024, w_in, 1024, MTOK, 1152, EpiStore{CRAW, 1056, 1056}, smem);
          PHASE_END
          PHASE_BEGIN(13)
            mla_norm_phase(CRAW, p.mla_q_a_norm + mi * 768, p.mla_kv_a_norm + mi * 256, CQN, CKVN, KROPE);
          PHASE_END
          PHASE_BEGIN(14)
            gemm_phase(CQN, 768, w_uq, 768, MTOK, 1536, EpiStore{Qq, 1536, 1536}, smem);
            gemm_phase(CKVN, 256, w_ukv, 256, MTOK, 2048, EpiStore{KVRAW, 2048, 2048}, smem);
          PHASE_END
          PHASE_BEGIN(15)
            mla_prep_phase(Qq, KVRAW, KROPE, Kk, p.mla_q_norm + mi * 96, p.mla_k_norm + mi * 96, RC, RS);
            mla_vt_phase(KVRAW, VT, smem);
          PHASE_END
          PHASE_BEGIN(16)
            for (int item = blockIdx.x; item < 2048; item += gridDim.x) mla_attn_item(Qq, Kk, VT, On, item, smem);
          PHASE_END
          PHASE_BEGIN(17)
            gemm_phase(On, 1024, w_out, 1024, MTOK, 1024, EpiResid{p.X, 1.0f}, smem);
          PHASE_END
        }
      }
    }
  }
}

static int count_phases() {
  int n = 0;
  for (int layer = 0; layer < 4; ++layer) {
    int kind = layer % 3;
    n += 3 + 3 + 1;
    n += kind == 0 ? 10 : kind == 1 ? 3 : 6;
  }
  return n;
}

extern "C" void kernel_launch(void* const* d_in, const int* in_sizes, int n_in, void* d_out, int out_size, void* d_ws, size_t ws_size, hipStream_t stream) {
  if (ws_size < WS_NEED) { fprintf(stderr, "workspace too small: %zu < %zu\n", ws_size, WS_NEED); return; }
  static int grid_blocks = 0;
  if (!grid_blocks) {
    int dev = 0, cus = 0, per_cu = 0;
    hipGetDevice(&dev);
    hipDeviceGetAttribute(&cus, hipDeviceAttributeMultiprocessorCount, dev);
    hipOccupancyMaxActiveBlocksPerMultiprocessor(&per_cu, mega, 256, 0);
    if (per_cu > 2) per_cu = 2;
    grid_blocks = cus * per_cu;
  }
  Params p{};
  const float** pf = (const float**)&p;
  for (int i = 0; i < 25; ++i) pf[i] = (const float*)d_in[i];
  p.X = (float*)d_out; p.ws = (char*)d_ws;
  const int total = count_phases();
#if MULTI_LAUNCH
  for (int ph = 0; ph < total; ++ph) {
    p.lo = ph; p.hi = ph + 1;
    hipLaunchKernelGGL(mega, dim3(grid_blocks), dim3(256), 0, stream, p);
  }
#else
  hipMemsetAsync((char*)d_ws + OFF_BAR, 0, 16384, stream);
  p.lo = 0; p.hi = total;
  void* args[] = {&p};
  hipError_t e = hipLaunchCooperativeKernel((void*)mega, dim3(grid_blocks), dim3(256), args, 0, stream);
  if (e != hipSuccess) fprintf(stderr, "cooperative launch failed: %s (grid %d)\n", hipGetErrorString(e), grid_blocks);
#endif
}
```

Measured before the change: 11.55 ms.

## Switch megakernel to 512-thread blocks with 256x256 GEMM tiles and 4-stage pipeline

Each block now has 512 threads, one per CU, in place of two 256-thread blocks per CU. Non-GEMM phases run as two virtual 256-thread sub-blocks, each with its own half of the doubled shared memory. The GEMM now uses 256x256 output tiles over 8 waves with a 4-stage LDS ring, and its global-to-LDS loads are interleaved between MFMA groups. MLA w_in is padded to 1280 columns to fit the wider N tile, and the sigmoid/SiLU divisions and decay multiplies switch to rcp and fma. The aim is more operand reuse per tile and better overlap of loads with compute. The cost is a larger register and LDS footprint, fewer separate blocks per CU, and more padding waste in the MLA GEMM.

```diff
diff --git a/kernel.hip b/kernel.hip
--- a/kernel.hip
+++ b/kernel.hip
@@ -63,14 +63,17 @@
   for (int o = 32; o > 0; o >>= 1) v += __shfl_xor(v, o);
   return v;
 }
-DI float sigmoidf_(float z) { return 1.f / (1.f + __expf(-z)); }
-DI float siluf_(float z) { return z / (1.f + __expf(-z)); }
+DI float sigmoidf_(float z) { return __builtin_amdgcn_rcpf(1.f + __expf(-z)); }
+DI float siluf_(float z) { return z * __builtin_amdgcn_rcpf(1.f + __expf(-z)); }
 DI int otid() { int t = threadIdx.x; asm volatile("" : "+v"(t)); return t; }
+DI int vtid() { return otid() & 255; }
+DI int vbid() { return blockIdx.x * 2 + (otid() >> 8); }
+DI int vgrid() { return gridDim.x * 2; }
 DI f32x4 zero4() { f32x4 z = {0.f, 0.f, 0.f, 0.f}; return z; }
 
 DI void init_tables(const Params& p) {
   float* LB = (float*)(p.ws + OFF_TAB); float* RC = LB + 4096; float* RS = RC + 65536;
-  const int gt = blockIdx.x * 256 + otid(), gs = gridDim.x * 256;
+  const int gt = vbid() * 256 + vtid(), gs = vgrid() * 256;
   for (int c = gt; c < 1024; c += gs) {
     float l0 = p.hg_lb_logits[c], l1 = p.hg_lb_logits[1024 + c], l2 = p.hg_lb_logits[2048 + c], l3 = p.hg_lb_logits[3072 + c];
     float mx = fmaxf(fmaxf(l0, l1), fmaxf(l2, l3));
@@ -91,8 +94,8 @@
 
 DI void cvt_tiles(const float* __restrict__ src, u16* __restrict__ dst, int K, int N, int Nd, int mode, char* smem) {
   float* tile = (float*)smem;
-  const int tk = K >> 6, tn = Nd >> 6, tid = otid();
-  for (int t = blockIdx.x; t < tk * tn; t += gridDim.x) {
+  const int tk = K >> 6, tn = Nd >> 6, tid = vtid();
+  for (int t = vbid(); t < tk * tn; t += vgrid()) {
     const int k0 = (t % tk) << 6, n0 = (t / tk) << 6;
     {
       const int nl = tid & 63, kq = tid >> 6;
@@ -135,22 +138,22 @@
       if (task == 4) { src = p.na_w_in + (size_t)mi * 1024 * 3072; off = OFF_WMIX; K = 1024; N = 3072; Nd = 3072; }
       else if (task == 5) { src = p.na_w_out + (size_t)mi * 1024 * 1024; off = OFF_WMIX + 6291456; K = 1024; N = 1024; Nd = 1024; }
     } else {
-      if (task == 4) { src = p.mla_w_in + (size_t)mi * 1024 * 1056; off = OFF_WMIX; K = 1024; N = 1056; Nd = 1152; }
-      else if (task == 5) { src = p.mla_w_uq + (size_t)mi * 768 * 1536; off = OFF_WMIX + 2359296; K = 768; N = 1536; Nd = 1536; }
-      else if (task == 6) { src = p.mla_w_ukv + (size_t)mi * 256 * 2048; off = OFF_WMIX + 4718592; K = 256; N = 2048; Nd = 2048; }
-      else if (task == 7) { src = p.mla_w_out + (size_t)mi * 1024 * 1024; off = OFF_WMIX + 5767168; K = 1024; N = 1024; Nd = 1024; }
+      if (task == 4) { src = p.mla_w_in + (size_t)mi * 1024 * 1056; off = OFF_WMIX; K = 1024; N = 1056; Nd = 1280; }
+      else if (task == 5) { src = p.mla_w_uq + (size_t)mi * 768 * 1536; off = OFF_WMIX + 2621440; K = 768; N = 1536; Nd = 1536; }
+      else if (task == 6) { src = p.mla_w_ukv + (size_t)mi * 256 * 2048; off = OFF_WMIX + 4980736; K = 256; N = 2048; Nd = 2048; }
+      else if (task == 7) { src = p.mla_w_out + (size_t)mi * 1024 * 1024; off = OFF_WMIX + 6029312; K = 1024; N = 1024; Nd = 1024; }
     }
     if (src) cvt_tiles(src, (u16*)(ws + off), K, N, Nd, mode, smem);
   }
 }
 
 DI void norm_phase(const float* __restrict__ src, const float* __restrict__ gain, u16* __restrict__ dst, float* copy_dst, int rows) {
-  const int lane = otid() & 63, wid = otid() >> 6;
+  const int lane = vtid() & 63, wid = vtid() >> 6;
   f32x4 g[4];
 #pragma unroll
   for (int i = 0; i < 4; ++i) g[i] = *(const f32x4*)(gain + i * 256 + lane * 4);
-  const int stride = gridDim.x * 4;
-  for (int row = blockIdx.x * 4 + wid; row < rows; row += stride * 4) {
+  const int stride = vgrid() * 4;
+  for (int row = vbid() * 4 + wid; row < rows; row += stride * 4) {
     f32x4 v[4][4];
 #pragma unroll
     for (int j = 0; j < 4; ++j) {
@@ -182,11 +185,11 @@
 
 #define GLDS16(gp, lp) __builtin_amdgcn_global_load_lds((const unsigned*)(gp), (unsigned*)(lp), 16, 0, 0)
 
-constexpr int G_STAGE = 24576, G_WOFF = 16384, G_NS = 3, G_MT = 8;
+constexpr int G_STAGE = 32768, G_WOFF = 16384, G_NS = 4, G_MT = 8;
 
 template <class Epi>
 DI void gemm_phase(const u16* __restrict__ A, int lda, const u16* __restrict__ W, int K, int Mrows, int Ncols, const Epi& epi, char* smem) {
-  const int mtn = Mrows >> 8, ntn = Ncols >> 7;
+  const int mtn = Mrows >> 8, ntn = Ncols >> 8;
   const int ntiles = mtn * ntn, nk = K >> 5;
   constexpr int GM = 16;
   const int bid = blockIdx.x, gsz = gridDim.x;
@@ -194,7 +197,7 @@
   const int total = my_tiles * nk;
   if (total > 0) {
     const int tid = otid(), lane = tid & 63, wid = tid >> 6;
-    const int wm = wid >> 1, wn = wid & 1, fr = lane & 15, fq = lane >> 4;
+    const int wm = wid >> 2, wn = wid & 3, fr = lane & 15, fq = lane >> 4;
     f32x4 acc[4][G_MT];
 #pragma unroll
     for (int i = 0; i < 4; ++i)
@@ -210,36 +213,41 @@
     {
       const int tile = bid, group = tile / (GM * ntn), rem = tile % (GM * ntn);
       const int mt = group * GM + (rem % GM), nt = rem / GM;
-      ga = A + ((size_t)mt * 256 + lrow) * lda + lc * 8; gw = W + ((size_t)nt * 128 + lrow) * K + lc * 8;
+      ga = A + ((size_t)mt * 256 + lrow) * lda + lc * 8; gw = W + ((size_t)nt * 256 + lrow) * K + lc * 8;
     }
     __builtin_amdgcn_s_barrier();
     asm volatile("" ::: "memory");
+#define G_ADV() do { if (++ik == nk) { ik = 0; ++ij; if (ij < my_tiles) { \
+        const int tile = bid + ij * gsz, group = tile / (GM * ntn), rem = tile % (GM * ntn); \
+        const int mt = group * GM + (rem % GM), nt = rem / GM; \
+        ga = A + ((size_t)mt * 256 + lrow) * lda + lc * 8; gw = W + ((size_t)nt * 256 + lrow) * K + lc * 8; } } } while (0)
 #define G_ISSUE(SLOT) do { \
       const int k0_ = ik << 5; char* sd_ = sdst + (SLOT) * G_STAGE; \
-      _Pragma("unroll") for (int i = 0; i < 4; ++i) GLDS16(ga + (size_t)(64 * i) * lda + k0_, sd_ + i * 4096); \
-      _Pragma("unroll") for (int i = 0; i < 2; ++i) GLDS16(gw + (size_t)(64 * i) * K + k0_, sd_ + G_WOFF + i * 4096); \
-      if (++ik == nk) { ik = 0; ++ij; if (ij < my_tiles) { \
-        const int tile = bid + ij * gsz, group = tile / (GM * ntn), rem = tile % (GM * ntn); \
-        const int mt = group * GM + (rem % GM), nt = rem / GM; \
-        ga = A + ((size_t)mt * 256 + lrow) * lda + lc * 8; gw = W + ((size_t)nt * 128 + lrow) * K + lc * 8; } } } while (0)
+      GLDS16(ga + k0_, sd_); GLDS16(ga + (size_t)128 * lda + k0_, sd_ + 8192); \
+      GLDS16(gw + k0_, sd_ + G_WOFF); GLDS16(gw + (size_t)128 * K + k0_, sd_ + G_WOFF + 8192); \
+      G_ADV(); } while (0)
     G_ISSUE(0);
     if (total > 1) G_ISSUE(1);
+    if (total > 2) G_ISSUE(2);
     int slot = 0, ck = 0, cj = 0;
     for (int step = 0; step < total; ++step) {
-      if (step + 1 < total) asm volatile("s_waitcnt vmcnt(6)" ::: "memory");
+      const int remn = total - 1 - step;
+      if (remn >= 2) asm volatile("s_waitcnt vmcnt(8)" ::: "memory");
+      else if (remn == 1) asm volatile("s_waitcnt vmcnt(4)" ::: "memory");
       else asm volatile("s_waitcnt vmcnt(0)" ::: "memory");
       __builtin_amdgcn_s_barrier();
       asm volatile("" ::: "memory");
-      if (step + 2 < total) {
-        int is = slot + 2; if (is >= G_NS) is -= G_NS;
-        G_ISSUE(is);
-      }
+      const bool doiss = step + 3 < total;
+      int isl = slot + 3; if (isl >= G_NS) isl -= G_NS;
+      char* sd2 = sdst + isl * G_STAGE;
+      const int k02 = ik << 5;
       const int cur = slot * G_STAGE;
       bf16x8 af[G_MT], wf[4];
 #pragma unroll
       for (int i = 0; i < 4; ++i) wf[i] = *(const bf16x8*)(sw_rd + cur + i * 1024);
 #pragma unroll
       for (int i = 0; i < 4; ++i) af[i] = *(const bf16x8*)(sa_rd + cur + i * 1024);
+      if (doiss) { GLDS16(ga + k02, sd2); GLDS16(ga + (size_t)128 * lda + k02, sd2 + 8192); }
       __builtin_amdgcn_sched_barrier(0);
       acc[0][0] = MFMA32(wf[0], af[0], acc[0][0]);
       __builtin_amdgcn_sched_barrier(0);
@@ -251,15 +259,18 @@
 #pragma unroll
         for (int nt = 0; nt < 4; ++nt) if (mt + nt > 0) acc[nt][mt] = MFMA32(wf[nt], af[mt], acc[nt][mt]);
       __builtin_amdgcn_sched_barrier(0);
+      if (doiss) { GLDS16(gw + k02, sd2 + G_WOFF); GLDS16(gw + (size_t)128 * K + k02, sd2 + G_WOFF + 8192); }
+      __builtin_amdgcn_sched_barrier(0);
 #pragma unroll
       for (int mt = 4; mt < G_MT; ++mt)
 #pragma unroll
         for (int nt = 0; nt < 4; ++nt) acc[nt][mt] = MFMA32(wf[nt], af[mt], acc[nt][mt]);
+      if (doiss) G_ADV();
       if (++slot == G_NS) slot = 0;
       if (++ck == nk) {
         const int tile = bid + cj * gsz, group = tile / (GM * ntn), rem = tile % (GM * ntn);
         const int mt = group * GM + (rem % GM), nt = rem / GM;
-        epi(acc, mt * 256 + wm * 128, nt * 128 + wn * 64, fr, fq);
+        epi(acc, mt * 256 + wm * 128, nt * 256 + wn * 64, fr, fq);
 #pragma unroll
         for (int i = 0; i < 4; ++i)
 #pragma unroll
@@ -268,6 +279,7 @@
       }
     }
 #undef G_ISSUE
+#undef G_ADV
   }
   __syncthreads();
 }
@@ -406,17 +418,17 @@
 DI void hg_prep_phase(const HgBufs& hb, char* smem) {
   u32x4 rq, rf, rb, rv;
   {
-    const int item0 = blockIdx.x, tid0 = otid();
+    const int item0 = vbid(), tid0 = vtid();
     if (item0 < 8192) {
       const size_t g0 = ((size_t)(item0 >> 11) * 4096 + ((item0 >> 3) & 255) * 16 + (tid0 >> 4)) * 1024 + (item0 & 7) * 128 + (tid0 & 15) * 8;
       rq = *(const u32x4*)(hb.Q + g0); rf = *(const u32x4*)(hb.LFf + g0); rb = *(const u32x4*)(hb.LFb + g0); rv = *(const u32x4*)(hb.V + g0);
     }
   }
-  for (int item = blockIdx.x; item < 8192; item += gridDim.x) {
+  for (int item = vbid(); item < 8192; item += vgrid()) {
   const int h = item & 7, n = (item >> 3) & 255, b = item >> 11;
   float* sq = (float*)smem; float* sbf = sq + 2112; float* sbb = sbf + 2112; float* skf = sbb + 2112;
   float* skb = skf + 2112; float* sv = skb + 2112; float* sP = sv + 2112; float* sA = sP + 5120;
-  const int tid = otid();
+  const int tid = vtid();
   const int row = tid >> 4, c8 = (tid & 15) * 8;
   const size_t tok0 = (size_t)b * 4096 + n * 16;
   const size_t gidx = (tok0 + row) * 1024 + h * 128 + c8;
@@ -430,7 +442,7 @@
     }
   }
   {
-    const int nx = item + gridDim.x;
+    const int nx = item + vgrid();
     if (nx < 8192) {
       const size_t g1 = ((size_t)(nx >> 11) * 4096 + ((nx >> 3) & 255) * 16 + row) * 1024 + (nx & 7) * 128 + c8;
       rq = *(const u32x4*)(hb.Q + g1); rf = *(const u32x4*)(hb.LFf + g1); rb = *(const u32x4*)(hb.LFb + g1); rv = *(const u32x4*)(hb.V + g1);
@@ -487,7 +499,7 @@
       if (t > s) {
         const f32x4 a = *(const f32x4*)(skf + t * 132 + d0), b2 = *(const f32x4*)(skf + t * 132 + d0 + 4);
 #pragma unroll
-        for (int e = 0; e < 4; ++e) { w[e] *= (1.f - a[e]); w[4 + e] *= (1.f - b2[e]); }
+        for (int e = 0; e < 4; ++e) { w[e] = fmaf(-w[e], a[e], w[e]); w[4 + e] = fmaf(-w[4 + e], b2[e], w[4 + e]); }
       }
       const f32x4 q0 = *(const f32x4*)(sq + t * 132 + d0), q1 = *(const f32x4*)(sq + t * 132 + d0 + 4);
       float part = 0.f;
@@ -505,7 +517,7 @@
       if (t < s) {
         const f32x4 a = *(const f32x4*)(skb + t * 132 + d0), b2 = *(const f32x4*)(skb + t * 132 + d0 + 4);
 #pragma unroll
-        for (int e = 0; e < 4; ++e) { w[e] *= (1.f - a[e]); w[4 + e] *= (1.f - b2[e]); }
+        for (int e = 0; e < 4; ++e) { w[e] = fmaf(-w[e], a[e], w[e]); w[4 + e] = fmaf(-w[4 + e], b2[e], w[4 + e]); }
       }
       const f32x4 q0 = *(const f32x4*)(sq + t * 132 + d0), q1 = *(const f32x4*)(sq + t * 132 + d0 + 4);
       float part = 0.f;
@@ -593,8 +605,8 @@
 }
 
 DI void hg_scan_phase(const HgBufs& hb, char* smem) {
-  const int tid = otid(), lane = tid & 63, wid = tid >> 6, fr = lane & 15, fq = lane >> 4;
-  for (int item = blockIdx.x; item < 128; item += gridDim.x) {
+  const int tid = vtid(), lane = tid & 63, wid = tid >> 6, fr = lane & 15, fq = lane >> 4;
+  for (int item = vbid(); item < 128; item += vgrid()) {
     const int vg = item & 1, dir = (item >> 1) & 1, h = (item >> 2) & 7, b = item >> 5;
     const u16* QI = dir ? hb.QIb : hb.QIf; const u16* KIT = dir ? hb.KITb : hb.KITf;
     const float* DEC = dir ? hb.DECb : hb.DECf; u16* Oout = dir ? hb.OB : hb.OF;
@@ -639,13 +651,13 @@
 }
 
 DI void hg_combine_phase(const HgBufs& hb, const float* __restrict__ gnorm, int rows) {
-  const int lane = otid() & 63, wid = otid() >> 6;
+  const int lane = vtid() & 63, wid = vtid() >> 6;
   const int h = lane >> 3, c16 = (lane & 7) * 16;
-  const int stride = gridDim.x * 4;
+  const int stride = vgrid() * 4;
   f32x4 gn[4];
 #pragma unroll
   for (int i = 0; i < 4; ++i) gn[i] = *(const f32x4*)(gnorm + c16 + i * 4);
-  for (int row = blockIdx.x * 4 + wid; row < rows; row += stride * 2) {
+  for (int row = vbid() * 4 + wid; row < rows; row += stride * 2) {
     u32x4 ra[2][2], rf[2][2], rb[2][2], rg[2][2];
 #pragma unroll
     for (int j = 0; j < 2; ++j) {
@@ -750,8 +762,8 @@
 }
 
 DI void mla_norm_phase(const u16* __restrict__ CRAW, const float* __restrict__ gq, const float* __restrict__ gkv, u16* __restrict__ CQN, u16* __restrict__ CKVN, float* __restrict__ KROPE) {
-  const int lane = otid() & 63, wid = otid() >> 6;
-  for (int row = blockIdx.x * 4 + wid; row < MTOK; row += gridDim.x * 4) {
+  const int lane = vtid() & 63, wid = vtid() >> 6;
+  for (int row = vbid() * 4 + wid; row < MTOK; row += vgrid() * 4) {
     const u16* c = CRAW + (size_t)row * 1056;
     f32x4 v[3]; float ss = 0.f;
 #pragma unroll
@@ -785,10 +797,10 @@
 
 DI void mla_prep_phase(u16* __restrict__ Q, const u16* __restrict__ KVRAW, const float* __restrict__ KROPE, u16* __restrict__ Kout,
                        const float* __restrict__ gq, const float* __restrict__ gk, const float* __restrict__ RC, const float* __restrict__ RS) {
-  const int lane = otid() & 63, wid = otid() >> 6;
+  const int lane = vtid() & 63, wid = vtid() >> 6;
   const int h = lane >> 2, sub = lane & 3;
   const float QS = 0.10206207261596577f * LOG2E;
-  for (int m = blockIdx.x * 4 + wid; m < MTOK; m += gridDim.x * 4) {
+  for (int m = vbid() * 4 + wid; m < MTOK; m += vgrid() * 4) {
     const int t = m & 4095;
     const f32x4 cs = *(const f32x4*)(RC + t * 16 + sub * 4), sn = *(const f32x4*)(RS + t * 16 + sub * 4);
 #pragma unroll
@@ -839,8 +851,8 @@
 
 DI void mla_vt_phase(const u16* __restrict__ KVRAW, u16* __restrict__ VT, char* smem) {
   u16* tile = (u16*)smem;
-  const int tid = otid();
-  for (int item = blockIdx.x; item < 8192; item += gridDim.x) {
+  const int tid = vtid();
+  for (int item = vbid(); item < 8192; item += vgrid()) {
     const int tt = item & 63, bh = item >> 6, b = bh >> 4, h = bh & 15;
     {
       const int row = tid >> 2, part = tid & 3;
@@ -869,7 +881,7 @@
 constexpr int FA_KROW = 208, FA_VROW = 144, FA_KT = 64 * FA_KROW, FA_BUF = FA_KT + 64 * FA_VROW;
 DI void mla_attn_item(const u16* __restrict__ Q, const u16* __restrict__ Kb, const u16* __restrict__ VT, u16* __restrict__ O, int item, char* smem) {
   const int qb = item & 15, bh = item >> 4, b = bh >> 4, h = bh & 15;
-  const int tid = otid(), lane = tid & 63, wid = tid >> 6, fr = lane & 15, fq = lane >> 4;
+  const int tid = vtid(), lane = tid & 63, wid = tid >> 6, fr = lane & 15, fq = lane >> 4;
   bf16x8 qf[4][3];
 #pragma unroll
   for (int qt = 0; qt < 4; ++qt) {
@@ -1067,13 +1079,14 @@
 #define PHASE_BEGIN(i) if (EN(i) && pc >= p.lo && pc < p.hi) for (int rep_ = 0; rep_ < 1 + (int)DUP(i); ++rep_) {
 #define PHASE_END } { if (pc >= p.lo && pc + 1 < p.hi) { if (pc == p.lo) grid.sync(); else { xcd_barrier(bar, st); if (BAR2) xcd_barrier(bar, st); } } ++pc; }
 
-__global__ void __launch_bounds__(256, 2) mega(Params p) {
-  __shared__ __attribute__((aligned(16))) char smem[73728 + 16];
+__global__ void __launch_bounds__(512) mega(Params p) {
+  __shared__ __attribute__((aligned(16))) char smem[147456 + 16];
   cg::grid_group grid = cg::this_grid();
   int pc = 0;
   char* ws = p.ws;
   unsigned* bar = (unsigned*)(ws + OFF_BAR);
-  volatile unsigned* st = (volatile unsigned*)(smem + 73728);
+  volatile unsigned* st = (volatile unsigned*)(smem + 147456);
+  char* vsmem = smem + (otid() >> 8) * 73728;
   if (threadIdx.x == 0) { st[0] = 0u; st[1] = 0u; (void)xb_add(&bar[XB_XCNT(xb_xcc_id())], 1u); }
   __syncthreads();
   u16* H = (u16*)(ws + OFF_H);
@@ -1090,7 +1103,7 @@
         u16* ACT = (u16*)R;
         PHASE_BEGIN(0)
           const bool first = (layer == 0 && stage == 0);
-          if (stage == 0) { if (layer == 0) init_tables(p); cvt_layer(p, layer, smem); }
+          if (stage == 0) { if (layer == 0) init_tables(p); cvt_layer(p, layer, vsmem); }
           norm_phase(first ? p.x : p.X, ng, H, first ? p.X : nullptr, MTOK);
         PHASE_END
         PHASE_BEGIN(1)
@@ -1116,10 +1129,10 @@
               gemm_phase(H + (size_t)half * 16384 * 1024, 1024, w_in, 1024, 16384, 5120, EpiHgIn{hb.Q, hb.LFf, hb.LFb, hb.V, hb.G, LB + layer * 1024}, smem);
             PHASE_END
             PHASE_BEGIN(5)
-              hg_prep_phase(hb, smem);
+              hg_prep_phase(hb, vsmem);
             PHASE_END
             PHASE_BEGIN(6)
-              hg_scan_phase(hb, smem);
+              hg_scan_phase(hb, vsmem);
             PHASE_END
             PHASE_BEGIN(7)
               hg_combine_phase(hb, p.hg_g_norm + mi * 128, 16384);
@@ -1135,8 +1148,8 @@
             gemm_phase(H, 1024, w_in, 1024, MTOK, 3072, EpiNaIn{Qn, Kn, VT, p.na_q_norm + mi * 64, p.na_k_norm + mi * 64}, smem);
           PHASE_END
           PHASE_BEGIN(10)
-            const int tid_ = otid(), lane = tid_ & 63, wid = tid_ >> 6, fr = lane & 15, fq = lane >> 4;
-            for (int item = blockIdx.x * 4 + wid; item < 32768; item += gridDim.x * 4)
+            const int tid_ = vtid(), lane = tid_ & 63, wid = tid_ >> 6, fr = lane & 15, fq = lane >> 4;
+            for (int item = vbid() * 4 + wid; item < 32768; item += vgrid() * 4)
               na_attn_item(Qn, Kn, VT, p.na_rpb + (size_t)mi * 16 * 15 * 31, On, item, fr, fq);
           PHASE_END
           PHASE_BEGIN(11)
@@ -1148,10 +1161,10 @@
           u16* CQN = (u16*)(R + 66 * MiB); u16* CKVN = (u16*)(R + 114 * MiB); u16* Kk = (u16*)(R + 66 * MiB);
           float* KROPE = (float*)(R + 162 * MiB);
           u16* Qq = (u16*)(R + 166 * MiB); u16* KVRAW = (u16*)(R + 262 * MiB);
-          const u16* w_in = (const u16*)(ws + OFF_WMIX); const u16* w_uq = (const u16*)(ws + OFF_WMIX + 2359296);
-          const u16* w_ukv = (const u16*)(ws + OFF_WMIX + 4718592); const u16* w_out = (const u16*)(ws + OFF_WMIX + 5767168);
+          const u16* w_in = (const u16*)(ws + OFF_WMIX); const u16* w_uq = (const u16*)(ws + OFF_WMIX + 2621440);
+          const u16* w_ukv = (const u16*)(ws + OFF_WMIX + 4980736); const u16* w_out = (const u16*)(ws + OFF_WMIX + 6029312);
           PHASE_BEGIN(12)
-            gemm_phase(H, 1024, w_in, 1024, MTOK, 1152, EpiStore{CRAW, 1056, 1056}, smem);
+            gemm_phase(H, 1024, w_in, 1024, MTOK, 1280, EpiStore{CRAW, 1056, 1056}, smem);
           PHASE_END
           PHASE_BEGIN(13)
             mla_norm_phase(CRAW, p.mla_q_a_norm + mi * 768, p.mla_kv_a_norm + mi * 256, CQN, CKVN, KROPE);
@@ -1162,10 +1175,10 @@
           PHASE_END
           PHASE_BEGIN(15)
             mla_prep_phase(Qq, KVRAW, KROPE, Kk, p.mla_q_norm + mi * 96, p.mla_k_norm + mi * 96, RC, RS);
-            mla_vt_phase(KVRAW, VT, smem);
+            mla_vt_phase(KVRAW, VT, vsmem);
           PHASE_END
           PHASE_BEGIN(16)
-            for (int item = blockIdx.x; item < 2048; item += gridDim.x) mla_attn_item(Qq, Kk, VT, On, item, smem);
+            for (int item = vbid(); item < 2048; item += vgrid()) mla_attn_item(Qq, Kk, VT, On, item, vsmem);
           PHASE_END
           PHASE_BEGIN(17)
             gemm_phase(On, 1024, w_out, 1024, MTOK, 1024, EpiResid{p.X, 1.0f}, smem);
@@ -1193,8 +1206,8 @@
     int dev = 0, cus = 0, per_cu = 0;
     hipGetDevice(&dev);
     hipDeviceGetAttribute(&cus, hipDeviceAttributeMultiprocessorCount, dev);
-    hipOccupancyMaxActiveBlocksPerMultiprocessor(&per_cu, mega, 256, 0);
-    if (per_cu > 2) per_cu = 2;
+    hipOccupancyMaxActiveBlocksPerMultiprocessor(&per_cu, mega, 512, 0);
+    if (per_cu > 1) per_cu = 1;
     grid_blocks = cus * per_cu;
   }
   Params p{};
@@ -1205,13 +1218,13 @@
 #if MULTI_LAUNCH
   for (int ph = 0; ph < total; ++ph) {
     p.lo = ph; p.hi = ph + 1;
-    hipLaunchKernelGGL(mega, dim3(grid_blocks), dim3(256), 0, stream, p);
+    hipLaunchKernelGGL(mega, dim3(grid_blocks), dim3(512), 0, stream, p);
   }
 #else
   hipMemsetAsync((char*)d_ws + OFF_BAR, 0, 16384, stream);
   p.lo = 0; p.hi = total;
   void* args[] = {&p};
-  hipError_t e = hipLaunchCooperativeKernel((void*)mega, dim3(grid_blocks), dim3(256), args, 0, stream);
+  hipError_t e = hipLaunchCooperativeKernel((void*)mega, dim3(grid_blocks), dim3(512), args, 0, stream);
   if (e != hipSuccess) fprintf(stderr, "cooperative launch failed: %s (grid %d)\n", hipGetErrorString(e), grid_blocks);
 #endif
 }
```

After: 11.03 ms. 4.5% less time.
